# Performance work log

Hardware: AMD Instinct MI355X
Metric: run time of the kernel (lower is better)

Reference implementation:

```python
"""Hybrid decoder trunk: 4 layers, YOCO-style dual path.

Layers 0..DEPTH//2-1 (mixer A): sandwich-normed token-mixing sub-layer with three
LongNet dilated sliding-window head groups plus 4 memory cross-attention heads,
then a sandwich-normed SwiGLU FFN.
After the last A layer (including its FFN) one RMSNorm + projection produces all
key/value-side tensors of native sparse attention (compressed-block K/V via a
block MLP, selection-branch K/V, window-branch K/V), shared by every B layer.
Layers DEPTH//2.. (mixer B): NSA heads (compressed, top-k selected, sliding
window, sigmoid-gated) plus 4 memory heads, then SwiGLU FFN, all sandwich-normed.
Inputs: x (BATCH, SEQ, D_MODEL), mem (BATCH, 256, D_MODEL), weights.
Output: (BATCH, SEQ, D_MODEL).
"""
import math
import jax, jax.numpy as jnp
from jax import lax

D_MODEL = 2048
BATCH = 4
SEQ = 2048
DEPTH = 4

HEAD_DIM = D_MODEL // 16
N_MEM = 256
MEM_HEADS = 4
DIL_GROUPS = ((128, 1), (512, 4), (2048, 16))
A_HEADS_PER_GROUP = D_MODEL // 256
A_BLOCK = 128
B_HEADS = 12
B_KV_GROUPS = 4
CMP_LEN = 32
CMP_STRIDE = 16
CMP_HIDDEN = 512
SLC_LEN = 64
SLC_TOPK = 16
SLC_Q_CHUNK = 16
SEL_FORCE = 1e4
WIN_LEN = 512
WIN_BLOCK = 128
D_FF = ((8 * D_MODEL // 3 + 255) // 256) * 256


def rmsnorm(x, g, eps=1e-6):
    xf = x.astype(jnp.float32)
    y = xf * lax.rsqrt(jnp.mean(xf * xf, axis=-1, keepdims=True) + eps)
    return (y * g.astype(jnp.float32)).astype(x.dtype)


def alibi_slopes(n):
    return 2.0 ** (-8.0 * jnp.arange(1, n + 1, dtype=jnp.float32) / n)


def masked_softmax(s, valid):
    """Softmax over last axis with mask; empty rows give zeros. Returns (p, lse)."""
    s = jnp.where(valid, s, -jnp.inf)
    m = jnp.max(s, axis=-1, keepdims=True)
    m = jnp.where(jnp.isfinite(m), m, 0.0)
    e = jnp.where(valid, jnp.exp(s - m), 0.0)
    den = jnp.maximum(jnp.sum(e, axis=-1, keepdims=True), 1e-30)
    return e / den, (m + jnp.log(den))[..., 0]


def banded_attention(q, k, v, slopes, max_dist, blk, pos_scale):
    """Causal banded attention: query t sees keys s with 0 <= t-s <= max_dist.
    q (B,L,H,D); k,v (B,L,G,D), H = G*r; ALiBi distance = (t-s)*pos_scale.
    Returns out (B,L,H,D), lse (B,L,H)."""
    B, L, H, D = q.shape
    G = k.shape[2]
    r = H // G
    nb = -(-L // blk)
    Lp = nb * blk
    n_prev = -(-max_dist // blk)
    qb = jnp.pad(q, ((0, 0), (0, Lp - L), (0, 0), (0, 0))).reshape(B, nb, blk, G, r, D)

    def band(t):
        t = jnp.pad(t, ((0, 0), (n_prev * blk, Lp - L), (0, 0), (0, 0)))
        t = t.reshape(B, nb + n_prev, blk, G, D)
        return jnp.concatenate([t[:, j:j + nb] for j in range(n_prev + 1)], axis=2)

    kb, vb = band(k), band(v)
    s = jnp.einsum('bnqgrd,bnkgd->bngrqk', qb, kb,
                   preferred_element_type=jnp.float32) / math.sqrt(D)
    qpos = jnp.arange(nb)[:, None] * blk + jnp.arange(blk)[None, :]
    kpos = jnp.arange(nb)[:, None] * blk + jnp.arange((n_prev + 1) * blk)[None, :] - n_prev * blk
    dist = qpos[:, :, None] - kpos[:, None, :]
    valid = (dist >= 0) & (dist <= max_dist) & (kpos[:, None, :] >= 0)
    bias = -slopes.reshape(1, G, r, 1, 1) * (dist * pos_scale).astype(jnp.float32)[:, None, None]
    p, lse = masked_softmax(s + bias, valid[:, None, None])
    o = jnp.einsum('bngrqk,bnkgd->bnqgrd', p.astype(v.dtype), vb).reshape(B, Lp, H, D)[:, :L]
    lse = lse.transpose(0, 1, 4, 2, 3).reshape(B, Lp, H)[:, :L]
    return o, lse


def dilated_attention(q, k, v):
    """LongNet mixture of dilations. q,k,v (B,S,3*Hg,D), group-major heads.
    Group g attends to distances 0,d,2d,..,w (keys gathered by stride d);
    head j of every group merged with weights softmax_g(lse). Returns (B,S,Hg,D)."""
    B, S, _, D = q.shape
    Hg = A_HEADS_PER_GROUP
    slopes = alibi_slopes(len(DIL_GROUPS) * Hg)
    outs, lses = [], []
    for gi, (w, d) in enumerate(DIL_GROUPS):
        sl = slice(gi * Hg, (gi + 1) * Hg)

        def to_cls(t):
            return t.reshape(B, S // d, d, Hg, D).transpose(0, 2, 1, 3, 4).reshape(B * d, S // d, Hg, D)

        o, lse = banded_attention(to_cls(q[:, :, sl]), to_cls(k[:, :, sl]), to_cls(v[:, :, sl]),
                                  slopes[sl], w // d, A_BLOCK, d)
        outs.append(o.reshape(B, d, S // d, Hg, D).transpose(0, 2, 1, 3, 4).reshape(B, S, Hg, D))
        lses.append(lse.reshape(B, d, S // d, Hg).transpose(0, 2, 1, 3).reshape(B, S, Hg))
    alpha = jax.nn.softmax(jnp.stack(lses, 0), axis=0)
    o = jnp.sum(alpha[..., None] * jnp.stack(outs, 0).astype(jnp.float32), axis=0)
    return o.astype(q.dtype)


def memory_attention(q, mem_n, w_kv):
    """q (B,S,MEM_HEADS,D) cross-attends the 256 memory tokens."""
    B, M, _ = mem_n.shape
    kv = (mem_n @ w_kv).reshape(B, M, 2, MEM_HEADS, HEAD_DIM)
    s = jnp.einsum('bshd,bmhd->bhsm', q, kv[:, :, 0],
                   preferred_element_type=jnp.float32) / math.sqrt(HEAD_DIM)
    p = jax.nn.softmax(s, axis=-1)
    return jnp.einsum('bhsm,bmhd->bshd', p.astype(q.dtype), kv[:, :, 1])


def compress_blocks(kr, pe, w1, w2):
    """kr (B,S,G,D) -> compressed tokens (B,N,G,D); MLP over each block of CMP_LEN
    keys (stride CMP_STRIDE) with intra-block position embedding pe (CMP_LEN,D)."""
    B, S, G, D = kr.shape
    n = (S - CMP_LEN) // CMP_STRIDE + 1
    idx = jnp.arange(n)[:, None] * CMP_STRIDE + jnp.arange(CMP_LEN)[None, :]
    blk = kr[:, idx] + pe[:, None, :].astype(kr.dtype)
    blk = blk.transpose(0, 1, 3, 2, 4).reshape(B, n, G, CMP_LEN * D)
    return jax.nn.gelu(blk @ w1) @ w2


def nsa_shared_kv(h, g, w, pe, wk1, wk2, wv1, wv2):
    """All key/value-side NSA tensors, computed once from the stream h."""
    B, S, _ = h.shape
    kv = (rmsnorm(h, g) @ w).reshape(B, S, 6, B_KV_GROUPS, HEAD_DIM)
    kc = compress_blocks(kv[:, :, 0], pe[0], wk1, wk2)
    vc = compress_blocks(kv[:, :, 1], pe[1], wv1, wv2)
    return kc, vc, kv[:, :, 2], kv[:, :, 3], kv[:, :, 4], kv[:, :, 5]


def selected_attention(qg, ks, vs, sel, slopes):
    """qg (B,S,G,r,D); ks,vs (B,S,G,D); sel (B,S,G,k) selected block ids."""
    B, S, G, r, D = qg.shape
    kk = sel.shape[-1]
    n_sel = S // SLC_LEN
    kb = ks.reshape(B, n_sel, SLC_LEN, G, D).transpose(0, 3, 1, 2, 4)
    vb = vs.reshape(B, n_sel, SLC_LEN, G, D).transpose(0, 3, 1, 2, 4)
    C = min(SLC_Q_CHUNK, S)
    nC = S // C
    q_ch = qg.reshape(B, nC, C, G, r, D).transpose(1, 0, 2, 3, 4, 5)
    s_ch = sel.reshape(B, nC, C, G, kk).transpose(1, 0, 2, 3, 4)
    t_ch = jnp.arange(S).reshape(nC, C)
    bi = jnp.arange(B)[:, None, None, None]
    gi = jnp.arange(G)[None, None, :, None]
    sl = slopes.reshape(G, r)

    def one(args):
        qc, sc, tc = args
        kg = kb[bi, gi, sc]
        vg = vb[bi, gi, sc]
        s = jnp.einsum('bcgrd,bcgkld->bcgrkl', qc, kg,
                       preferred_element_type=jnp.float32) / math.sqrt(D)
        kpos = sc[..., None] * SLC_LEN + jnp.arange(SLC_LEN)
        dist = tc[None, :, None, None, None] - kpos
        bias = -sl[None, None, :, :, None, None] * dist[:, :, :, None].astype(jnp.float32)
        p, _ = masked_softmax((s + bias).reshape(B, C, G, r, kk * SLC_LEN),
                              (dist >= 0).reshape(B, C, G, 1, kk * SLC_LEN))
        p = p.reshape(B, C, G, r, kk, SLC_LEN)
        return jnp.einsum('bcgrkl,bcgkld->bcgrd', p.astype(vg.dtype), vg)

    o = lax.map(one, (q_ch, s_ch, t_ch))
    return o.transpose(1, 0, 2, 3, 4, 5).reshape(B, S, G * r, D)


def nsa_attention(q, gates, shared):
    """q (B,S,H,D); gates (B,S,H,3) in (0,1). Returns (B,S,H,D)."""
    kc, vc, ks, vs, kw, vw = shared
    B, S, H, D = q.shape
    G = B_KV_GROUPS
    r = H // G
    slopes = alibi_slopes(H)
    sl = slopes.reshape(G, r)
    qg = q.reshape(B, S, G, r, D)
    t = jnp.arange(S)
    n_cmp = kc.shape[1]
    cend = jnp.arange(n_cmp) * CMP_STRIDE + CMP_LEN - 1
    dist_c = t[:, None] - cend[None, :]
    s = jnp.einsum('bsgrd,bngd->bsgrn', qg, kc,
                   preferred_element_type=jnp.float32) / math.sqrt(D)
    bias = -sl[None, :, :, None] * dist_c[:, None, None, :].astype(jnp.float32)
    p_c, _ = masked_softmax(s + bias, (dist_c >= 0)[:, None, None, :])
    o_cmp = jnp.einsum('bsgrn,bngd->bsgrd', p_c.astype(vc.dtype), vc).reshape(B, S, H, D)
    n_sel = S // SLC_LEN
    cs = jnp.arange(n_cmp) * CMP_STRIDE
    ss = jnp.arange(n_sel) * SLC_LEN
    ov = jnp.clip(jnp.minimum(cs[:, None] + CMP_LEN, ss[None, :] + SLC_LEN)
                  - jnp.maximum(cs[:, None], ss[None, :]), 0).astype(jnp.float32) / CMP_LEN
    imp = jnp.einsum('bsgrn,nj->bsgj', p_c, ov)
    jb = jnp.arange(n_sel)[None, :]
    cur = (t // SLC_LEN)[:, None]
    forced = (jb == 0) | (jb == cur) | (jb == cur - 1)
    imp = jnp.where(forced[:, None], SEL_FORCE, jnp.where((jb > cur)[:, None], -SEL_FORCE, imp))
    _, sel = lax.top_k(imp, min(SLC_TOPK, n_sel))
    o_slc = selected_attention(qg, ks, vs, sel, slopes)
    o_win, _ = banded_attention(q, kw, vw, slopes, WIN_LEN - 1, WIN_BLOCK, 1)
    o = (gates[..., 0:1] * o_cmp.astype(jnp.float32) + gates[..., 1:2] * o_slc.astype(jnp.float32)
         + gates[..., 2:3] * o_win.astype(jnp.float32))
    return o.astype(q.dtype)


def mixer_a(u, mem_n, w_in, w_mem_kv, w_out):
    B, S, _ = u.shape
    na = len(DIL_GROUPS) * A_HEADS_PER_GROUP
    proj = u @ w_in
    qkv = proj[..., :3 * na * HEAD_DIM].reshape(B, S, 3, na, HEAD_DIM)
    mq = proj[..., 3 * na * HEAD_DIM:].reshape(B, S, MEM_HEADS, HEAD_DIM)
    o_dil = dilated_attention(qkv[:, :, 0], qkv[:, :, 1], qkv[:, :, 2])
    o_mem = memory_attention(mq, mem_n, w_mem_kv)
    return jnp.concatenate([o_dil.reshape(B, S, -1), o_mem.reshape(B, S, -1)], axis=-1) @ w_out


def mixer_b(u, mem_n, shared, w_in, w_mem_kv, w_out):
    B, S, _ = u.shape
    qd = B_HEADS * HEAD_DIM
    proj = u @ w_in
    q = proj[..., :qd].reshape(B, S, B_HEADS, HEAD_DIM)
    gates = jax.nn.sigmoid(proj[..., qd:qd + 3 * B_HEADS].astype(jnp.float32)).reshape(B, S, B_HEADS, 3)
    mq = proj[..., qd + 3 * B_HEADS:].reshape(B, S, MEM_HEADS, HEAD_DIM)
    o_nsa = nsa_attention(q, gates, shared)
    o_mem = memory_attention(mq, mem_n, w_mem_kv)
    return jnp.concatenate([o_nsa.reshape(B, S, -1), o_mem.reshape(B, S, -1)], axis=-1) @ w_out


def swiglu(u, w_gu, w_down):
    gu = u @ w_gu
    return (jax.nn.silu(gu[..., :D_FF]) * gu[..., D_FF:]) @ w_down


def setup_inputs(seed: int = 0) -> dict:
    key = jax.random.key(seed)
    ks = jax.random.split(key, 17)
    n_a = DEPTH // 2
    n_b = DEPTH - n_a
    na = len(DIL_GROUPS) * A_HEADS_PER_GROUP
    a_cols = 3 * na * HEAD_DIM + MEM_HEADS * HEAD_DIM
    b_cols = B_HEADS * HEAD_DIM + 3 * B_HEADS + MEM_HEADS * HEAD_DIM
    a_out_in = A_HEADS_PER_GROUP * HEAD_DIM + MEM_HEADS * HEAD_DIM
    b_out_in = B_HEADS * HEAD_DIM + MEM_HEADS * HEAD_DIM
    f = jnp.float32

    def w(k, shape, fan_in):
        return jax.random.normal(k, shape, f) * fan_in ** -0.5

    return {
        "x": jax.random.normal(ks[0], (BATCH, SEQ, D_MODEL), f),
        "mem": jax.random.normal(ks[1], (BATCH, N_MEM, D_MODEL), f),
        "norm_g": 1.0 + 0.01 * jax.random.normal(ks[2], (DEPTH, 5, D_MODEL), f),
        "a_w_in": w(ks[3], (n_a, D_MODEL, a_cols), D_MODEL),
        "a_w_out": w(ks[4], (n_a, a_out_in, D_MODEL), a_out_in),
        "b_w_in": w(ks[5], (n_b, D_MODEL, b_cols), D_MODEL),
        "b_w_out": w(ks[6], (n_b, b_out_in, D_MODEL), b_out_in),
        "mem_w_kv": w(ks[7], (DEPTH, D_MODEL, 2 * MEM_HEADS * HEAD_DIM), D_MODEL),
        "ffn_w_gu": w(ks[8], (DEPTH, D_MODEL, 2 * D_FF), D_MODEL),
        "ffn_w_down": w(ks[9], (DEPTH, D_FF, D_MODEL), D_FF),
        "kv_norm_g": 1.0 + 0.01 * jax.random.normal(ks[10], (D_MODEL,), f),
        "kv_w": w(ks[11], (D_MODEL, 6 * B_KV_GROUPS * HEAD_DIM), D_MODEL),
        "cmp_pe": 0.02 * jax.random.normal(ks[12], (2, CMP_LEN, HEAD_DIM), f),
        "cmp_wk1": w(ks[13], (CMP_LEN * HEAD_DIM, CMP_HIDDEN), CMP_LEN * HEAD_DIM),
        "cmp_wk2": w(ks[14], (CMP_HIDDEN, HEAD_DIM), CMP_HIDDEN),
        "cmp_wv1": w(ks[15], (CMP_LEN * HEAD_DIM, CMP_HIDDEN), CMP_LEN * HEAD_DIM),
        "cmp_wv2": w(ks[16], (CMP_HIDDEN, HEAD_DIM), CMP_HIDDEN),
    }


def reference(x, mem, norm_g, a_w_in, a_w_out, b_w_in, b_w_out, mem_w_kv, ffn_w_gu,
              ffn_w_down, kv_norm_g, kv_w, cmp_pe, cmp_wk1, cmp_wk2, cmp_wv1, cmp_wv2):
    n_a = DEPTH // 2
    shared = None
    for l in range(DEPTH):
        g = norm_g[l]
        mem_n = rmsnorm(mem, g[4])
        u = rmsnorm(x, g[0])
        if l < n_a:
            o = mixer_a(u, mem_n, a_w_in[l], mem_w_kv[l], a_w_out[l])
        else:
            if l == n_a:
                shared = nsa_shared_kv(x, kv_norm_g, kv_w, cmp_pe, cmp_wk1, cmp_wk2, cmp_wv1, cmp_wv2)
            o = mixer_b(u, mem_n, shared, b_w_in[l - n_a], mem_w_kv[l], b_w_out[l - n_a])
        x = x + rmsnorm(o, g[1])
        x = x + rmsnorm(swiglu(rmsnorm(x, g[2]), ffn_w_gu[l], ffn_w_down[l]), g[3])
    return x
```

## Files before the change

### kernel.hip

```cpp
#include <hip/hip_runtime.h>
#include <hip/hip_cooperative_groups.h>
#include <cstdio>
#include <cstring>
namespace cg = cooperative_groups;
#define REP_P0 1
#define REP_GEMM 1
#define REP_ATT 1
#define REP_SYNC 1

#define LAS __attribute__((address_space(3)))
typedef unsigned short bf16_t;
typedef short bf16x8 __attribute__((ext_vector_type(8)));
typedef float f32x4 __attribute__((ext_vector_type(4)));
typedef float f32x2 __attribute__((ext_vector_type(2)));
typedef unsigned u32x4 __attribute__((ext_vector_type(4)));
typedef unsigned u32x2 __attribute__((ext_vector_type(2)));
typedef __bf16 bf16x2_t __attribute__((ext_vector_type(2)));

constexpr int D_MODEL = 2048, NTOK = 8192, SEQ = 2048, NBATCH = 4, DFF = 5632, HD = 128;
constexpr int A_COLS = 9728, B_COLS_SRC = 2084, B_COLS = 2304, NCMP = 127;
constexpr int NWAVES = 8, NTHREADS = 512;
constexpr int LDS_MAIN = 131072; constexpr int LDS_BYTES = LDS_MAIN + 64;

constexpr size_t SZ_WAIN = (size_t)A_COLS * 2048 * 2, SZ_WAOUT = (size_t)2048 * 1536 * 2, SZ_WBIN = (size_t)B_COLS * 2048 * 2, SZ_WBOUT = (size_t)2048 * 2048 * 2;
constexpr size_t SZ_WGU = (size_t)11264 * 2048 * 2, SZ_WDOWN = (size_t)2048 * 5632 * 2, SZ_WC1 = (size_t)512 * 4096 * 2, SZ_WC2 = (size_t)256 * 512 * 2;
constexpr size_t WS_WAIN = 0;
constexpr size_t WS_WAOUT = WS_WAIN + 2 * SZ_WAIN;
constexpr size_t WS_WBIN = WS_WAOUT + 2 * SZ_WAOUT;
constexpr size_t WS_WBOUT = WS_WBIN + 2 * SZ_WBIN;
constexpr size_t WS_WMEM = WS_WBOUT + 2 * SZ_WBOUT;
constexpr size_t WS_WGU = WS_WMEM + (size_t)4096 * 2048 * 2;
constexpr size_t WS_WDOWN = WS_WGU + 4 * SZ_WGU;
constexpr size_t WS_WKV = WS_WDOWN + 4 * SZ_WDOWN;
constexpr size_t WS_WC1 = WS_WKV + (size_t)3072 * 2048 * 2;
constexpr size_t WS_WC2 = WS_WC1 + 2 * SZ_WC1;
constexpr size_t WS_PROJ = WS_WC2 + 2 * SZ_WC2;
constexpr size_t WS_OBUF = WS_PROJ + (size_t)NTOK * A_COLS * 2;
constexpr size_t WS_XH = WS_OBUF + (size_t)NTOK * 2048 * 4;
constexpr size_t WS_CAT = WS_XH + (size_t)NTOK * 2048 * 2;
constexpr size_t WS_KVS = WS_CAT + (size_t)NTOK * 2048 * 2;
constexpr size_t WS_MEMKV = WS_KVS + (size_t)NTOK * 3072 * 2;
constexpr size_t WS_MEMHAT = WS_MEMKV + (size_t)1024 * 4096 * 2;
constexpr size_t WS_HID = WS_MEMHAT + (size_t)1024 * 2048 * 2;
constexpr size_t WS_KCV = WS_HID + (size_t)2 * 2048 * 512 * 2;
constexpr size_t WS_SEL = WS_KCV + (size_t)2 * 2048 * 256 * 2;
constexpr size_t WS_BAR = WS_SEL + (size_t)NTOK * 4 * 4;
constexpr size_t WS_BAR_BYTES = 16384;
constexpr size_t WS_END = WS_BAR + WS_BAR_BYTES;

#define LDS_WAIT() asm volatile("s_waitcnt lgkmcnt(0)" ::: "memory")
__device__ __forceinline__ unsigned f2bf(float f) { unsigned u = __builtin_bit_cast(unsigned, f); return (u + 0x7fffu + ((u >> 16) & 1u)) >> 16; }
__device__ __forceinline__ unsigned pk2(float lo, float hi) { const f32x2 v = {lo, hi}; return __builtin_bit_cast(unsigned, __builtin_convertvector(v, bf16x2_t)); }
__device__ __forceinline__ float bflo(unsigned w) { return __builtin_bit_cast(float, w << 16); }
__device__ __forceinline__ float bfhi(unsigned w) { return __builtin_bit_cast(float, w & 0xffff0000u); }
__device__ __forceinline__ float wave_sum(float v) {
#pragma unroll
    for (int o = 1; o < 64; o <<= 1) v += __shfl_xor(v, o);
    return v;
}
__device__ __forceinline__ float wave_max(float v) {
#pragma unroll
    for (int o = 1; o < 64; o <<= 1) v = fmaxf(v, __shfl_xor(v, o));
    return v;
}


#define XB_TMO      128
#define XB_XCNT(j)  (256  + 64 * (j))
#define XB_XSUB(j)  (1280 + 64 * (j))
#define XB_XGEN(j)  (2304 + 64 * (j))
#define XB_TOP      3328
#define XB_TOPGEN   3392
#define XCD_BAR_WORDS 3456
#define XB_SPIN_CAP (1u << 18)
__device__ __forceinline__ unsigned xb_ld(unsigned* p)              { return __hip_atomic_load(p, __ATOMIC_RELAXED, __HIP_MEMORY_SCOPE_AGENT); }
__device__ __forceinline__ unsigned xb_add(unsigned* p, unsigned v) { return __hip_atomic_fetch_add(p, v, __ATOMIC_RELAXED, __HIP_MEMORY_SCOPE_AGENT); }
__device__ __forceinline__ unsigned xb_xcc_id() { return (unsigned)__builtin_amdgcn_s_getreg((3 << 11) | 20) & 0xFu; }
#define XB_SPIN(cond, bar) do { unsigned _sp = 0; while (cond) { __builtin_amdgcn_s_sleep(1); \
    if ((++_sp & 255u) == 0u) { if (xb_ld(&(bar)[XB_TMO])) break; if (_sp > XB_SPIN_CAP) { atomicAdd(&(bar)[XB_TMO], 1u); break; } } } } while (0)
struct XcdBarrier { unsigned* bar; unsigned x; volatile LAS unsigned* st; };
__device__ __forceinline__ XcdBarrier xcd_barrier_post(unsigned* bar, volatile LAS unsigned* st) {
    XcdBarrier b; b.bar = bar; b.x = xb_xcc_id(); b.st = st;
    if (threadIdx.x == 0) (void)xb_add(&bar[XB_XCNT(b.x)], 1u);
    return b;
}
__device__ __forceinline__ void xcd_barrier_complete(unsigned* bar, unsigned x, unsigned& nloc, unsigned& nx) {
    const unsigned G = gridDim.x * gridDim.y * gridDim.z;
    unsigned sum, cnt, mine, sp = 0u;
    for (;;) {
        sum = 0u; cnt = 0u; mine = 0u;
#pragma unroll
        for (unsigned j = 0; j < 16; ++j) { const unsigned c = xb_ld(&bar[XB_XCNT(j)]); sum += c; cnt += (c > 0u) ? 1u : 0u; mine = (j == x) ? c : mine; }
        if (sum == G) break;
        __builtin_amdgcn_s_sleep(1);
        if ((++sp & 255u) == 0u) { if (xb_ld(&bar[XB_TMO])) break; if (sp > XB_SPIN_CAP) { atomicAdd(&bar[XB_TMO], 1u); break; } }
    }
    nloc = mine > 0u ? mine : 1u; nx = cnt > 0u ? cnt : 1u;
}
__device__ __forceinline__ void xcd_barrier(const XcdBarrier& b) {
    asm volatile("s_waitcnt vmcnt(0)" ::: "memory");
    __syncthreads();
    if (threadIdx.x == 0) {
        unsigned* bar = b.bar;
        __builtin_amdgcn_s_waitcnt(0);
        unsigned nloc = b.st[0], nx = b.st[1];
        if (nloc == 0u) { xcd_barrier_complete(bar, b.x, nloc, nx); b.st[0] = nloc; b.st[1] = nx; }
        const unsigned old = xb_add(&bar[XB_XSUB(b.x)], 1u);
        const unsigned gen = old / nloc;
        if (old + 1u == (gen + 1u) * nloc) {
            __builtin_amdgcn_fence(__ATOMIC_RELEASE, "agent");
            asm volatile("s_waitcnt vmcnt(0)" ::: "memory");
            const unsigned og = xb_add(&bar[XB_TOP], 1u);
            const unsigned tg = og / nx;
            if (og + 1u == (tg + 1u) * nx) xb_add(&bar[XB_TOPGEN], 1u);
            else XB_SPIN(xb_ld(&bar[XB_TOPGEN]) == tg, bar);
            __builtin_amdgcn_fence(__ATOMIC_ACQUIRE, "agent");
            xb_add(&bar[XB_XGEN(b.x)], 1u);
            asm volatile("s_waitcnt vmcnt(0)" ::: "memory");
        } else {
            XB_SPIN(xb_ld(&bar[XB_XGEN(b.x)]) == gen, bar);
            __builtin_amdgcn_fence(__ATOMIC_ACQUIRE, "agent");
            asm volatile("s_waitcnt vmcnt(0)" ::: "memory");
        }
    }
    __syncthreads();
}

namespace pg8 {
constexpr int BM = 256, BK = 64, HALF = 128, HTB = HALF * BK * 2, STAGE_BYTES = 8 * HTB, NXCD = 8, WGM = 8;
__device__ __forceinline__ int lds_byte(int r, int c) { const int st = (r >> 4) * 2 + (c >> 5), rr = r & 15, cc = c & 31, ob = rr * 64 + cc * 2; return st * 1024 + (ob ^ (((ob >> 9) & 1) << 5)); }
__device__ __forceinline__ void stage_rc(int b, int& R, int& C) { const int st = b / 1024, sb = b % 1024, swz = sb ^ (((sb >> 9) & 1) << 5); R = (st >> 1) * 16 + swz / 64; C = (st & 1) * 32 + (swz % 64) / 2; }
__device__ __forceinline__ int perm32(int rho) { const int n = rho >> 4, i = rho & 15; return 8 * (i >> 2) + 4 * n + (i & 3); }
struct Unit { int pm, pn; };
struct Gemm { const bf16_t* A; const bf16_t* Bt; int M, N, K; };
struct StaticOrder {
    int nM, nN, nwg, G, c;
    __device__ void init(int M, int N, int G_, int c_) { nM = M / BM; nN = N / BM; nwg = nM * nN; G = G_; c = c_; }
    __device__ bool next(int i, Unit& u) const {
        const long L = (long)i * G + c; if (L >= nwg) return false;
        int wgid = (int)L; { const int q = nwg / NXCD, r = nwg % NXCD, xcd = wgid % NXCD, off = wgid / NXCD; wgid = (xcd < r ? xcd * (q + 1) : r * (q + 1) + (xcd - r) * q) + off; }
        const int nig = WGM * nN, gid = wgid / nig, fm = gid * WGM, gsz = (nM - fm) < WGM ? (nM - fm) : WGM;
        u.pm = fm + ((wgid % nig) % gsz); u.pn = (wgid % nig) / gsz; return true;
    }
    __device__ __forceinline__ void a_ready(const Unit&) const {}
    __device__ __forceinline__ void done(const Unit&) const {}
};
__device__ __forceinline__ unsigned cvt_pk_bf16(float lo, float hi) { const f32x2 v = {lo, hi}; return __builtin_bit_cast(unsigned, __builtin_convertvector(v, bf16x2_t)); }

struct EpiF32 {
    static constexpr bool PERM = false;
    float* C; int ldc;
    __device__ __forceinline__ void operator()(const f32x4 (&acc)[2][2][4][2], const Unit& u, int wr, int wc, int fr, int fq) const {
        const int row0 = u.pm * BM + wr * 64 + fr, col0 = u.pn * BM + wc * 32 + 4 * fq;
#pragma unroll
        for (int ai = 0; ai < 2; ++ai)
#pragma unroll
            for (int m = 0; m < 4; ++m) { float* rowp = C + (size_t)(row0 + ai * HALF + m * 16) * ldc + col0;
#pragma unroll
                for (int bj = 0; bj < 2; ++bj)
#pragma unroll
                    for (int n = 0; n < 2; ++n) *(f32x4*)(rowp + bj * HALF + n * 16) = acc[ai][bj][m][n]; }
    }
};
__device__ __forceinline__ float gelu_tanh(float x) { const float t = 1.5957691216f * (x + 0.044715f * x * x * x); return x / (1.0f + __expf(-t)); }
template <int ACT  > struct EpiBf16 {
    static constexpr bool PERM = true;
    bf16_t* O; int ldc;
    __device__ __forceinline__ void operator()(const f32x4 (&acc)[2][2][4][2], const Unit& u, int wr, int wc, int fr, int fq) const {
        const int row0 = u.pm * BM + wr * 64 + fr, col0 = u.pn * BM + wc * 32 + 8 * fq;
#pragma unroll
        for (int ai = 0; ai < 2; ++ai)
#pragma unroll
            for (int m = 0; m < 4; ++m) { bf16_t* rowp = O + (size_t)(row0 + ai * HALF + m * 16) * ldc + col0;
#pragma unroll
                for (int bj = 0; bj < 2; ++bj) { f32x4 v0 = acc[ai][bj][m][0], v1 = acc[ai][bj][m][1];
                    if (ACT == 1) {
#pragma unroll
                        for (int j = 0; j < 4; ++j) { v0[j] = gelu_tanh(v0[j]); v1[j] = gelu_tanh(v1[j]); } }
                    u32x4 w; w.x = cvt_pk_bf16(v0[0], v0[1]); w.y = cvt_pk_bf16(v0[2], v0[3]); w.z = cvt_pk_bf16(v1[0], v1[1]); w.w = cvt_pk_bf16(v1[2], v1[3]);
                    *(u32x4*)(rowp + bj * HALF) = w; } }
    }
};
struct EpiSwiGLU {
    static constexpr bool PERM = true;
    bf16_t* O; int ldc;
    __device__ __forceinline__ void operator()(const f32x4 (&acc)[2][2][4][2], const Unit& u, int wr, int wc, int fr, int fq) const {
        const int row0 = u.pm * BM + wr * 64 + fr, col0 = u.pn * HALF + wc * 32 + 8 * fq;
#pragma unroll
        for (int ai = 0; ai < 2; ++ai)
#pragma unroll
            for (int m = 0; m < 4; ++m) { bf16_t* rowp = O + (size_t)(row0 + ai * HALF + m * 16) * ldc + col0;
                f32x4 v0, v1;
#pragma unroll
                for (int j = 0; j < 4; ++j) { const float g0 = acc[ai][0][m][0][j], g1 = acc[ai][0][m][1][j];
                    v0[j] = g0 / (1.0f + __expf(-g0)) * acc[ai][1][m][0][j]; v1[j] = g1 / (1.0f + __expf(-g1)) * acc[ai][1][m][1][j]; }
                u32x4 w; w.x = cvt_pk_bf16(v0[0], v0[1]); w.y = cvt_pk_bf16(v0[2], v0[3]); w.z = cvt_pk_bf16(v1[0], v1[1]); w.w = cvt_pk_bf16(v1[2], v1[3]);
                *(u32x4*)rowp = w; }
    }
};

template <class Epi, class Sched>
__device__ __forceinline__ void gemm_phase(LAS unsigned char* lds, const Gemm g, const Sched& S, const Epi& E) {
    int tid_ = threadIdx.x; asm volatile("" : "+v"(tid_));
    const int tid = tid_, wid = __builtin_amdgcn_readfirstlane(tid >> 6), lane = tid & 63, wr = wid >> 2, wc = wid & 3, fr = lane & 15, fq = lane >> 4;
    const int K = g.K, nt = K / BK;
    unsigned voffA[2], voffB[2];
#pragma unroll
    for (int i = 0; i < 2; ++i) { int R, C; stage_rc(tid * 16 + i * 8192, R, C); const int Rb = Epi::PERM ? ((R & ~31) + perm32(R & 31)) : R;
        voffA[i] = (unsigned)(R * K + C) * 2u; voffB[i] = (unsigned)(Rb * K + C) * 2u; }
    const size_t kstep = (size_t)(BK * 2);
    const size_t hstep = (size_t)HALF * K * 2;
    const size_t tstep = 2 * hstep;
    const unsigned ldsw = (unsigned)wid * 1024u;
    const int aoff = lds_byte(wr * 64 + fr, fq * 8), boff = lds_byte(wc * 32 + fr, fq * 8);
#define PG8_SA(b, h) (((b) * 2 + (h)) * HTB)
#define PG8_SB(b, h) ((4 + (b) * 2 + (h)) * HTB)
#define PG8_STAGE(bufoff, gbase, voff) do { _Pragma("unroll") for (int _i = 0; _i < 2; ++_i) \
        __builtin_amdgcn_global_load_lds((const unsigned*)((const char*)(gbase) + (voff)[_i]), (LAS unsigned*)(lds + (bufoff) + ldsw + _i * 8192), 16, 0, 0); } while (0)
#define PG8_LDA(dst, b, h) do { _Pragma("unroll") for (int m = 0; m < 4; ++m) _Pragma("unroll") for (int k = 0; k < 2; ++k) dst[m][k] = *(const LAS bf16x8*)(lds + PG8_SA(b, h) + aoff + m * 2048 + k * 1024); } while (0)
#define PG8_LDB(dst, b, h) do { _Pragma("unroll") for (int n = 0; n < 2; ++n) _Pragma("unroll") for (int k = 0; k < 2; ++k) dst[n][k] = *(const LAS bf16x8*)(lds + PG8_SB(b, h) + boff + n * 2048 + k * 1024); } while (0)
#define PG8_MMA(ai, bj, At, Bt) do { __builtin_amdgcn_s_setprio(1); _Pragma("unroll") for (int m = 0; m < 4; ++m) _Pragma("unroll") for (int n = 0; n < 2; ++n) _Pragma("unroll") for (int k = 0; k < 2; ++k) \
        acc[ai][bj][m][n] = __builtin_amdgcn_mfma_f32_16x16x32_bf16(Bt[n][k], At[m][k], acc[ai][bj][m][n], 0, 0, 0); __builtin_amdgcn_s_setprio(0); } while (0)
#define PG8_WAIT_V(n) asm volatile("s_waitcnt vmcnt(" #n ")" ::: "memory")
#define PG8_WAIT_L(n) asm volatile("s_waitcnt lgkmcnt(" #n ")" ::: "memory")
#define PG8_BAR __builtin_amdgcn_s_barrier()
#define PG8_SCHED __builtin_amdgcn_sched_barrier(0)
    Unit cur, nxt; int ui = 0;
    if (!S.next(0, cur)) return;
    f32x4 acc[2][2][4][2];
#pragma unroll
    for (int a = 0; a < 2; ++a)
#pragma unroll
        for (int b = 0; b < 2; ++b)
#pragma unroll
            for (int m = 0; m < 4; ++m)
#pragma unroll
                for (int n = 0; n < 2; ++n) acc[a][b][m][n] = (f32x4){0.f, 0.f, 0.f, 0.f};
    bf16x8 At[4][2], B0[2][2], B1[2][2];
    const char* cA = (const char*)g.A + (size_t)cur.pm * tstep; const char* cB = (const char*)g.Bt + (size_t)cur.pn * tstep;
    S.a_ready(cur);
    PG8_STAGE(PG8_SB(0, 0), cB, voffB); PG8_STAGE(PG8_SA(0, 0), cA, voffA); PG8_STAGE(PG8_SB(0, 1), cB + hstep, voffB); PG8_STAGE(PG8_SA(0, 1), cA + hstep, voffA);
    if (wr == 1) PG8_BAR;
    PG8_WAIT_V(4); PG8_BAR;
    PG8_STAGE(PG8_SB(1, 0), cB + kstep, voffB); PG8_STAGE(PG8_SA(1, 0), cA + kstep, voffA); PG8_STAGE(PG8_SB(1, 1), cB + hstep + kstep, voffB);
    PG8_WAIT_V(6); PG8_BAR;
    for (;;) {
        const bool has_next = S.next(ui + 1, nxt);
        const char* nA = has_next ? (const char*)g.A + (size_t)nxt.pm * tstep : cA; const char* nB = has_next ? (const char*)g.Bt + (size_t)nxt.pn * tstep : cB;
        for (int t = 0; t < nt; t += 2) {
            const bool last = (t == nt - 2);
            const char* a1 = cA + (size_t)(t + 1) * kstep;
            const char* a2 = last ? nA : cA + (size_t)(t + 2) * kstep; const char* b2 = last ? nB : cB + (size_t)(t + 2) * kstep;
            const char* a3 = a2 + kstep; const char* b3 = b2 + kstep;
            if (last && has_next) S.a_ready(nxt);
            PG8_LDB(B0, 0, 0); PG8_SCHED; PG8_LDA(At, 0, 0); PG8_STAGE(PG8_SA(1, 1), a1 + hstep, voffA);
            PG8_WAIT_L(8); PG8_BAR; PG8_WAIT_L(0); PG8_MMA(0, 0, At, B0); PG8_BAR; PG8_SCHED;
            PG8_LDB(B1, 0, 1); PG8_STAGE(PG8_SB(0, 0), b2, voffB);
            PG8_BAR; PG8_WAIT_L(0); PG8_MMA(0, 1, At, B1); PG8_BAR;
            PG8_LDA(At, 0, 1); PG8_STAGE(PG8_SA(0, 0), a2, voffA);
            PG8_BAR; PG8_WAIT_L(0); PG8_MMA(1, 0, At, B0); PG8_BAR; PG8_SCHED;
            PG8_STAGE(PG8_SB(0, 1), b2 + hstep, voffB);
            PG8_WAIT_V(6); PG8_BAR; PG8_MMA(1, 1, At, B1); PG8_BAR;
            PG8_LDB(B0, 1, 0); PG8_SCHED; PG8_LDA(At, 1, 0); PG8_STAGE(PG8_SA(0, 1), a2 + hstep, voffA);
            PG8_WAIT_L(8); PG8_BAR; PG8_WAIT_L(0); PG8_MMA(0, 0, At, B0); PG8_BAR; PG8_SCHED;
            PG8_LDB(B1, 1, 1); PG8_STAGE(PG8_SB(1, 0), b3, voffB);
            PG8_BAR; PG8_WAIT_L(0); PG8_MMA(0, 1, At, B1); PG8_BAR;
            PG8_LDA(At, 1, 1); PG8_STAGE(PG8_SA(1, 0), a3, voffA);
            PG8_BAR; PG8_WAIT_L(0); PG8_MMA(1, 0, At, B0); PG8_BAR; PG8_SCHED;
            PG8_STAGE(PG8_SB(1, 1), b3 + hstep, voffB);
            PG8_WAIT_V(6); PG8_BAR; PG8_MMA(1, 1, At, B1); PG8_BAR;
        }
        E(acc, cur, wr, wc, fr, fq); S.done(cur);
        if (!has_next) break;
#pragma unroll
        for (int a = 0; a < 2; ++a)
#pragma unroll
            for (int b = 0; b < 2; ++b)
#pragma unroll
                for (int m = 0; m < 4; ++m)
#pragma unroll
                    for (int n = 0; n < 2; ++n) acc[a][b][m][n] = (f32x4){0.f, 0.f, 0.f, 0.f};
        cur = nxt; cA = nA; cB = nB; ++ui;
    }
    PG8_WAIT_V(0);
    if (wr == 0) PG8_BAR;
    PG8_BAR;
#undef PG8_SA
#undef PG8_SB
#undef PG8_STAGE
#undef PG8_LDA
#undef PG8_LDB
#undef PG8_MMA
#undef PG8_WAIT_V
#undef PG8_WAIT_L
#undef PG8_BAR
#undef PG8_SCHED
}
}

struct JobDesc { unsigned long long in_off, dst_off; int in_idx, gain_idx, gain_off, ldw, col0, ncols, K, nrows, mode, pad; };
constexpr int MAXJOBS = 32;
struct Params { const float* in[17]; float* out; unsigned char* ws; JobDesc jobs[MAXJOBS]; int njobs, pad; };
enum { I_X = 0, I_MEM, I_NORMG, I_AWIN, I_AWOUT, I_BWIN, I_BWOUT, I_MEMWKV, I_WGU, I_WDOWN, I_KVNG, I_KVW, I_PE, I_WK1, I_WK2, I_WV1, I_WV2 };

struct ConvJob { const float* W; const float* gain; bf16_t* dst; int ldw, col0, ncols, K, nrows, mode; };
__device__ __forceinline__ bool conv_get(const Params& p, int j, ConvJob& J) {
    if (j >= p.njobs) return false;
    const JobDesc& d = p.jobs[j];
    J.W = p.in[d.in_idx] + d.in_off; J.gain = d.gain_idx >= 0 ? p.in[d.gain_idx] + d.gain_off : nullptr; J.dst = (bf16_t*)(p.ws + d.dst_off);
    J.ldw = d.ldw; J.col0 = d.col0; J.ncols = d.ncols; J.K = d.K; J.nrows = d.nrows; J.mode = d.mode;
    return true;
}
__device__ __forceinline__ void conv_load(const ConvJob& J, int it, int nblk, int lane, f32x4 (&v)[8], float (&gv)[8]) {
    const int kb = it / nblk, nb = it - kb * nblk, k0 = 64 * kb, n = 32 * nb + 4 * (lane & 7), kr = lane >> 3;
    const bool ok = n < J.ncols;
    const int sc = J.mode == 1 ? (((n >> 7) & 1) * 5632 + (n >> 8) * 128 + (n & 127)) : (J.col0 + n);
    const float* src = J.W + (size_t)(k0 + kr) * J.ldw + sc;
#pragma unroll
    for (int i = 0; i < 8; ++i) { v[i] = ok ? *(const f32x4*)(src + (size_t)(8 * i) * J.ldw) : (f32x4){0.f, 0.f, 0.f, 0.f}; gv[i] = J.gain ? J.gain[k0 + kr + 8 * i] : 1.0f; }
}
__device__ __forceinline__ void conv_run(const ConvJob& J, LAS float* scr, int gw, int ngw, int lane) {
    const int nblk = J.nrows / 32, kblk = J.K / 64, items = nblk * kblk;
    const int c4 = lane & 7, kr = lane >> 3, rn = lane & 31, half = lane >> 5;
    f32x4 cur[8], nxt[8]; float gc[8], gn[8];
    int it = gw;
    if (it < items) conv_load(J, it, nblk, lane, cur, gc);
    for (; it < items; it += ngw) {
        const bool more = it + ngw < items;
        if (more) conv_load(J, it + ngw, nblk, lane, nxt, gn);
        const int kb = it / nblk, nb = it - kb * nblk, k0 = 64 * kb, n0 = 32 * nb;
#pragma unroll
        for (int i = 0; i < 8; ++i) *(LAS f32x4*)(scr + (kr + 8 * i) * 36 + 4 * c4) = cur[i] * gc[i];
        LDS_WAIT();
#pragma unroll
        for (int i = 0; i < 4; ++i) { const int c = 2 * i + half; const LAS float* t = scr + (8 * c) * 36 + rn;
            u32x4 o; o.x = pk2(t[0 * 36], t[1 * 36]); o.y = pk2(t[2 * 36], t[3 * 36]); o.z = pk2(t[4 * 36], t[5 * 36]); o.w = pk2(t[6 * 36], t[7 * 36]);
            *(u32x4*)(J.dst + (size_t)(n0 + rn) * J.K + k0 + 8 * c) = o; }
        LDS_WAIT();
        if (more) {
#pragma unroll
            for (int i = 0; i < 8; ++i) { cur[i] = nxt[i]; gc[i] = gn[i]; } }
    }
}

__device__ __forceinline__ void rms_row(const float* xrow, bf16_t* orow, float* copy, int lane) {
    const f32x4* xr = (const f32x4*)xrow + lane;
    f32x4 v[8]; float s = 0.f;
#pragma unroll
    for (int j = 0; j < 8; ++j) { v[j] = xr[64 * j]; s += (v[j].x * v[j].x + v[j].y * v[j].y) + (v[j].z * v[j].z + v[j].w * v[j].w); }
    const float rs = rsqrtf(wave_sum(s) * (1.f / 2048.f) + 1e-6f);
    u32x2* o8 = (u32x2*)orow + lane;
#pragma unroll
    for (int j = 0; j < 8; ++j) { u32x2 w; w.x = pk2(v[j].x * rs, v[j].y * rs); w.y = pk2(v[j].z * rs, v[j].w * rs); o8[64 * j] = w; }
    if (copy) { f32x4* c4 = (f32x4*)copy + lane;
#pragma unroll
        for (int j = 0; j < 8; ++j) c4[64 * j] = v[j]; }
}
__device__ __forceinline__ void rowop_row(float* xrow, const float* orow, const float* gain, bf16_t* hrow, int lane) {
    const f32x4* o4 = (const f32x4*)orow + lane; f32x4* x4 = (f32x4*)xrow + lane; const f32x4* g4 = (const f32x4*)gain + lane;
    f32x4 o[8]; float s = 0.f;
#pragma unroll
    for (int j = 0; j < 8; ++j) { o[j] = o4[64 * j]; s += (o[j].x * o[j].x + o[j].y * o[j].y) + (o[j].z * o[j].z + o[j].w * o[j].w); }
    const float rs = rsqrtf(wave_sum(s) * (1.f / 2048.f) + 1e-6f);
    float s2 = 0.f;
#pragma unroll
    for (int j = 0; j < 8; ++j) { const f32x4 g = g4[64 * j]; f32x4 x = x4[64 * j]; x = x + o[j] * rs * g; x4[64 * j] = x; o[j] = x; s2 += (x.x * x.x + x.y * x.y) + (x.z * x.z + x.w * x.w); }
    const float rs2 = rsqrtf(wave_sum(s2) * (1.f / 2048.f) + 1e-6f);
    u32x2* o8 = (u32x2*)hrow + lane;
#pragma unroll
    for (int j = 0; j < 8; ++j) { u32x2 w; w.x = pk2(o[j].x * rs2, o[j].y * rs2); w.y = pk2(o[j].z * rs2, o[j].w * rs2); o8[64 * j] = w; }
}

__device__ __forceinline__ float dot128(const bf16_t* kp, const LAS float* qs) {
    const u32x4* k4 = (const u32x4*)kp; float s = 0.f;
#pragma unroll 4
    for (int c = 0; c < 16; ++c) { const u32x4 w = k4[c]; const f32x4 a = *(const LAS f32x4*)(qs + 8 * c), b = *(const LAS f32x4*)(qs + 8 * c + 4);
        s += bflo(w.x) * a.x + bfhi(w.x) * a.y + bflo(w.y) * a.z + bfhi(w.y) * a.w + bflo(w.z) * b.x + bfhi(w.z) * b.y + bflo(w.w) * b.z + bfhi(w.w) * b.w; }
    return s;
}
__device__ __forceinline__ void load_q(const bf16_t* q, LAS float* qs, int lane) {
    const unsigned w = *(const unsigned*)(q + 2 * lane);
    LDS_WAIT();
    qs[2 * lane] = bflo(w) * 0.08838834764831845f; qs[2 * lane + 1] = bfhi(w) * 0.08838834764831845f;
    LDS_WAIT();
}
template <class KF>
__device__ __forceinline__ void attn_wave(const KF& kf, int nkeys, const LAS float* qs, LAS float* sc, int lane, float& o0, float& o1, float& mOut, float& denOut) {
    float m = -INFINITY;
    for (int base = 0; base < nkeys; base += 64) {
        const int i = base + lane; float s = -INFINITY;
        if (i < nkeys) { const bf16_t* kp; const bf16_t* vp; float bias; if (kf(i, kp, vp, bias)) s = dot128(kp, qs) + bias; sc[i] = s; }
        m = fmaxf(m, s);
    }
    m = wave_max(m); if (m == -INFINITY) m = 0.f;
    LDS_WAIT();
    float sum = 0.f;
    for (int i = lane; i < nkeys; i += 64) { const float s = sc[i]; const float e = (s == -INFINITY) ? 0.f : __expf(s - m); sc[i] = e; sum += e; }
    sum = wave_sum(sum); const float den = fmaxf(sum, 1e-30f);
    LDS_WAIT();
    float a0 = 0.f, a1 = 0.f;
#pragma unroll 4
    for (int i = 0; i < nkeys; ++i) { const float pr = sc[i]; const bf16_t* kp; const bf16_t* vp; float bias; kf(i, kp, vp, bias);
        const unsigned w = *(const unsigned*)(vp + 2 * lane); a0 += pr * bflo(w); a1 += pr * bfhi(w); }
    o0 = a0 / den; o1 = a1 / den; mOut = m; denOut = den;
}

__device__ __forceinline__ void mem_attn_item(const bf16_t* proj, int ldp, int mqoff, const bf16_t* memkv, int l, bf16_t* cat, int ldc, int memoff, int t, int h, LAS float* qs, LAS float* sc, int lane_) {
    int lane = lane_; asm volatile("" : "+v"(lane));
    const int b = t >> 11;
    load_q(proj + (size_t)t * ldp + mqoff + h * HD, qs, lane);
    const bf16_t* kb = memkv + (size_t)(b * 256) * 4096 + l * 1024 + h * HD;
    auto kf = [&](int i, const bf16_t*& kp, const bf16_t*& vp, float& bias) { kp = kb + (size_t)i * 4096; vp = kp + 512; bias = 0.f; return true; };
    float o0, o1, m, den; attn_wave(kf, 256, qs, sc, lane, o0, o1, m, den);
    *(unsigned*)(cat + (size_t)t * ldc + memoff + h * HD + 2 * lane) = pk2(o0, o1);
}
__device__ __forceinline__ void atta_item(const bf16_t* proj, bf16_t* cat, int t, int j, LAS float* qs, LAS float* sc, int lane_) {
    int lane = lane_; asm volatile("" : "+v"(lane));
    const int b = t >> 11, s = t & 2047;
    float og0[3], og1[3], lse[3];
#pragma unroll
    for (int gi = 0; gi < 3; ++gi) {
        const int d = gi == 0 ? 1 : (gi == 1 ? 4 : 16), hh = gi * 8 + j;
        const float slope = exp2f(-8.0f * (float)(hh + 1) / 24.0f);
        load_q(proj + (size_t)t * A_COLS + hh * HD, qs, lane);
        const bf16_t* kbase = proj + (size_t)(b * SEQ) * A_COLS + 3072 + hh * HD;
        auto kf = [&](int i, const bf16_t*& kp, const bf16_t*& vp, float& bias) { const int sp = s - i * d; const int spc = sp < 0 ? 0 : sp;
            kp = kbase + (size_t)spc * A_COLS; vp = kp + 3072; bias = -slope * (float)(i * d); return sp >= 0; };
        float m, den; attn_wave(kf, 129, qs, sc, lane, og0[gi], og1[gi], m, den);
        lse[gi] = m + __logf(den);
    }
    const float mx = fmaxf(lse[0], fmaxf(lse[1], lse[2]));
    const float e0 = __expf(lse[0] - mx), e1 = __expf(lse[1] - mx), e2 = __expf(lse[2] - mx), inv = 1.0f / (e0 + e1 + e2);
    const float r0 = (e0 * og0[0] + e1 * og0[1] + e2 * og0[2]) * inv, r1 = (e0 * og1[0] + e1 * og1[1] + e2 * og1[2]) * inv;
    *(unsigned*)(cat + (size_t)t * 1536 + j * HD + 2 * lane) = pk2(r0, r1);
}
__device__ __forceinline__ void attb_item(const bf16_t* proj, const bf16_t* kvs, const bf16_t* kc, const bf16_t* vc, bf16_t* cat, int t, int g, LAS float* qs, LAS float* sc, LAS float* pc, LAS int* blk, int lane_) {
    int lane = lane_; asm volatile("" : "+v"(lane));
    const int b = t >> 11, s = t & 2047, cur = s >> 6;
    float oc0[3], oc1[3];
#pragma unroll
    for (int r = 0; r < 3; ++r) {
        const int h = 3 * g + r; const float slope = exp2f(-8.0f * (float)(h + 1) / 12.0f);
        load_q(proj + (size_t)t * B_COLS + h * HD, qs, lane);
        auto kf = [&](int n, const bf16_t*& kp, const bf16_t*& vp, float& bias) { const int cend = 16 * n + 31; const size_t row = (size_t)((b * NCMP + n) * 4 + g);
            kp = kc + row * 256; vp = vc + row * 256; bias = -slope * (float)(s - cend); return s >= cend; };
        float m, den; attn_wave(kf, NCMP, qs, pc + r * 128, lane, oc0[r], oc1[r], m, den);
        const float inv = 1.0f / den;
        for (int i = lane; i < 128; i += 64) pc[r * 128 + i] = (i < NCMP) ? pc[r * 128 + i] * inv : 0.f;
        LDS_WAIT();
    }
    const int jb = lane & 31;
    float imp = 0.f;
#pragma unroll
    for (int r = 0; r < 3; ++r) { const LAS float* P = pc + r * 128; const int n0 = 4 * jb;
        imp += (n0 >= 1 ? 0.5f * P[n0 - 1] : 0.f) + P[n0] + P[n0 + 1] + P[n0 + 2] + 0.5f * P[n0 + 3]; }
    const bool forced = (jb == 0) || (jb == cur) || (jb == cur - 1);
    imp = forced ? 1e4f : (jb > cur ? -1e4f : imp);
    int rank = 0;
    for (int o = 0; o < 32; ++o) { const float v = __shfl(imp, o); rank += (v > imp || (v == imp && o < jb)) ? 1 : 0; }
    const bool sel = (rank < 16) && (jb <= cur);
    const unsigned mask = (unsigned)(__ballot(sel && lane < 32) & 0xffffffffull);
    const int nsel = __popc(mask);
    if (lane < 16) { int cnt = 0, bsel = 0; for (int jj = 0; jj < 32; ++jj) { if ((mask >> jj) & 1u) { if (cnt == lane) bsel = jj; ++cnt; } } blk[lane] = bsel; }
    LDS_WAIT();
#pragma unroll
    for (int r = 0; r < 3; ++r) {
        const int h = 3 * g + r; const float slope = exp2f(-8.0f * (float)(h + 1) / 12.0f);
        load_q(proj + (size_t)t * B_COLS + h * HD, qs, lane);
        const bf16_t* kvb = kvs + (size_t)(b * SEQ) * 3072 + g * HD;
        auto kfs = [&](int i, const bf16_t*& kp, const bf16_t*& vp, float& bias) { const int sp = 64 * blk[i >> 6] + (i & 63);
            kp = kvb + (size_t)sp * 3072 + 2 * 512; vp = kp + 512; bias = -slope * (float)(s - sp); return sp <= s; };
        float os0, os1, m, den; attn_wave(kfs, nsel * 64, qs, sc, lane, os0, os1, m, den);
        auto kfw = [&](int i, const bf16_t*& kp, const bf16_t*& vp, float& bias) { const int sp = s - i; const int spc = sp < 0 ? 0 : sp;
            kp = kvb + (size_t)spc * 3072 + 4 * 512; vp = kp + 512; bias = -slope * (float)i; return sp >= 0; };
        float ow0, ow1; attn_wave(kfw, 512, qs, sc, lane, ow0, ow1, m, den);
        const bf16_t* gp = proj + (size_t)t * B_COLS + 2048 + h * 3;
        const float g0 = 1.0f / (1.0f + __expf(-bflo((unsigned)gp[0]))), g1 = 1.0f / (1.0f + __expf(-bflo((unsigned)gp[1]))), g2 = 1.0f / (1.0f + __expf(-bflo((unsigned)gp[2])));
        const float r0 = g0 * oc0[r] + g1 * os0 + g2 * ow0, r1 = g0 * oc1[r] + g1 * os1 + g2 * ow1;
        *(unsigned*)(cat + (size_t)t * 2048 + h * HD + 2 * lane) = pk2(r0, r1);
    }
}


typedef short s16x4 __attribute__((ext_vector_type(4)));
constexpr int AT_ROWB = 272, AT_TILEB = 64 * AT_ROWB, AT_STAGEB = 2 * AT_TILEB;
constexpr int AT_AUX = 2 * AT_STAGEB;
constexpr float SCALE2 = 0.12751743f;
constexpr float LOG2E = 1.4426950408889634f, LN2 = 0.6931471805599453f;
struct AttnArgs {
    const bf16_t* q; size_t qstride;
    const bf16_t* k; const bf16_t* v; size_t kvstride;
    unsigned tilemask;
    int nkeys, qpos0, kmul, maxdist;
    float slope2;
};
__device__ __forceinline__ void at_gload(const AttnArgs& A, int kt, int tid, u32x4 (&kr)[2], u32x4 (&vr)[2]) {
#pragma unroll
    for (int i = 0; i < 2; ++i) { const int id = tid + 512 * i, row = id >> 4, c16 = id & 15; const size_t off = (size_t)(64 * kt + row) * A.kvstride + 8 * c16;
        kr[i] = *(const u32x4*)(A.k + off); vr[i] = *(const u32x4*)(A.v + off); }
}
__device__ __forceinline__ void at_lstore(LAS unsigned char* st, int tid, const u32x4 (&kr)[2], const u32x4 (&vr)[2]) {
#pragma unroll
    for (int i = 0; i < 2; ++i) { const int id = tid + 512 * i, row = id >> 4, c16 = id & 15;
        *(LAS u32x4*)(st + row * AT_ROWB + c16 * 16) = kr[i]; *(LAS u32x4*)(st + AT_TILEB + row * AT_ROWB + c16 * 16) = vr[i]; }
}
__device__ __forceinline__ bf16x8 pack8(const f32x4& a, const f32x4& b) {
    u32x4 w; w.x = pg8::cvt_pk_bf16(a[0], a[1]); w.y = pg8::cvt_pk_bf16(a[2], a[3]); w.z = pg8::cvt_pk_bf16(b[0], b[1]); w.w = pg8::cvt_pk_bf16(b[2], b[3]);
    return __builtin_bit_cast(bf16x8, w);
}
__device__ __forceinline__ bf16x8 tr_pair(const LAS unsigned char* p0, const LAS unsigned char* p1) {
    const s16x4 lo = __builtin_amdgcn_ds_read_tr16_b64_v4i16((LAS s16x4*)p0), hi = __builtin_amdgcn_ds_read_tr16_b64_v4i16((LAS s16x4*)p1);
    return __builtin_shufflevector(lo, hi, 0, 1, 2, 3, 4, 5, 6, 7);
}
template <bool USE_SEL>
__device__ __forceinline__ void attn_core(LAS unsigned char* lds, const AttnArgs& A, unsigned selmask, int tid, f32x4 (&o)[8], float& m, float& l) {
    const int lane = tid & 63, wave = tid >> 6, fr = lane & 15, fq = lane >> 4, row = wave * 16 + fr, qpos = A.qpos0 + row;
    bf16x8 qf[4];
    { const bf16_t* qp = A.q + (size_t)row * A.qstride + 8 * fq;
#pragma unroll
      for (int dc = 0; dc < 4; ++dc) qf[dc] = *(const bf16x8*)(qp + 32 * dc); }
    m = -INFINITY; l = 0.f;
#pragma unroll
    for (int db = 0; db < 8; ++db) o[db] = (f32x4){0.f, 0.f, 0.f, 0.f};
    unsigned tm = A.tilemask;
    if (tm == 0u) return;
    u32x4 kr[2], vr[2];
    int kt = __builtin_ctz(tm); tm &= tm - 1;
    at_gload(A, kt, tid, kr, vr); at_lstore(lds, tid, kr, vr); __syncthreads();
    int cur = 0;
    for (;;) {
        const bool has_next = tm != 0u; int ktn = 0;
        if (has_next) { ktn = __builtin_ctz(tm); tm &= tm - 1; at_gload(A, ktn, tid, kr, vr); }
        const LAS unsigned char* st = lds + cur * AT_STAGEB;
        f32x4 s[4];
        { const LAS unsigned char* kbase = st + fr * AT_ROWB + fq * 16;
#pragma unroll
          for (int kb = 0; kb < 4; ++kb) { s[kb] = (f32x4){0.f, 0.f, 0.f, 0.f};
#pragma unroll
              for (int dc = 0; dc < 4; ++dc) { const bf16x8 kf = *(const LAS bf16x8*)(kbase + kb * 16 * AT_ROWB + dc * 64); s[kb] = __builtin_amdgcn_mfma_f32_16x16x32_bf16(kf, qf[dc], s[kb], 0, 0, 0); } } }
        float tmax = -INFINITY;
        const bool tsel = USE_SEL ? (((selmask >> kt) & 1u) != 0u) : true;
#pragma unroll
        for (int kb = 0; kb < 4; ++kb)
#pragma unroll
            for (int e = 0; e < 4; ++e) { const int kidx = 64 * kt + 16 * kb + 4 * fq + e, dist = qpos - A.kmul * kidx;
                const bool valid = tsel && (dist >= 0) && (dist <= A.maxdist) && (kidx < A.nkeys);
                const float x = valid ? (s[kb][e] * SCALE2 - A.slope2 * (float)dist) : -INFINITY; s[kb][e] = x; tmax = fmaxf(tmax, x); }
        tmax = fmaxf(tmax, __shfl_xor(tmax, 16)); tmax = fmaxf(tmax, __shfl_xor(tmax, 32));
        const float mnew = fmaxf(m, tmax), muse = (mnew == -INFINITY) ? 0.f : mnew, alpha = __builtin_amdgcn_exp2f(m - muse);
        m = mnew; l *= alpha;
#pragma unroll
        for (int db = 0; db < 8; ++db) o[db] *= alpha;
#pragma unroll
        for (int kb = 0; kb < 4; ++kb)
#pragma unroll
            for (int e = 0; e < 4; ++e) { const float pv = __builtin_amdgcn_exp2f(s[kb][e] - muse); s[kb][e] = pv; l += pv; }
        { const LAS unsigned char* vbase = st + AT_TILEB + (4 * fq + (fr >> 2)) * AT_ROWB + 8 * (fr & 3);
#pragma unroll
          for (int c = 0; c < 2; ++c) { const bf16x8 pf = pack8(s[2 * c], s[2 * c + 1]);
#pragma unroll
              for (int db = 0; db < 8; ++db) { const bf16x8 vf = tr_pair(vbase + c * 32 * AT_ROWB + db * 32, vbase + c * 32 * AT_ROWB + 16 * AT_ROWB + db * 32);
                  o[db] = __builtin_amdgcn_mfma_f32_16x16x32_bf16(vf, pf, o[db], 0, 0, 0); } } }
        if (has_next) at_lstore(lds + (cur ^ 1) * AT_STAGEB, tid, kr, vr);
        __syncthreads();
        if (!has_next) break;
        kt = ktn; cur ^= 1;
    }
    l += __shfl_xor(l, 16); l += __shfl_xor(l, 32);
}
__device__ __forceinline__ void at_store_o(bf16_t* orow, const f32x4 (&o)[8], float inv, int fq) {
#pragma unroll
    for (int db = 0; db < 8; ++db) { u32x2 w; w.x = pg8::cvt_pk_bf16(o[db][0] * inv, o[db][1] * inv); w.y = pg8::cvt_pk_bf16(o[db][2] * inv, o[db][3] * inv); *(u32x2*)(orow + 16 * db + 4 * fq) = w; }
}
__device__ __forceinline__ void mem_attn_wg(LAS unsigned char* lds, const bf16_t* proj, int ldp, int mqoff, const bf16_t* memkv, int l, bf16_t* cat, int ldc, int memoff, int b, int h, int qb, int tid_) {
    int tid = tid_; asm volatile("" : "+v"(tid));
    const int t0 = b * SEQ + qb * 128;
    AttnArgs A; A.q = proj + (size_t)t0 * ldp + mqoff + h * HD; A.qstride = ldp; A.k = memkv + (size_t)(b * 256) * 4096 + l * 1024 + h * HD; A.v = A.k + 512; A.kvstride = 4096;
    A.tilemask = 0xFu; A.nkeys = 256; A.qpos0 = 1 << 20; A.kmul = 0; A.maxdist = 0x7fffffff; A.slope2 = 0.f;
    f32x4 o[8]; float m, lsum; attn_core<false>(lds, A, 0u, tid, o, m, lsum);
    const int lane = tid & 63, row = (tid >> 6) * 16 + (lane & 15);
    at_store_o(cat + (size_t)(t0 + row) * ldc + memoff + h * HD, o, 1.0f / fmaxf(lsum, 1e-30f), lane >> 4);
}
__device__ __forceinline__ void dil_attn_wg(LAS unsigned char* lds, const bf16_t* proj, bf16_t* og, float* lse, int b, int hh, int x, int tid_) {
    int tid = tid_; asm volatile("" : "+v"(tid));
    const int gi = hh >> 3, j = hh & 7, d = gi == 0 ? 1 : (gi == 1 ? 4 : 16), nqb = 16 / d, r = x / nqb, qb = x % nqb, c0 = qb * 128, L = SEQ / d;
    const float slope = exp2f(-8.0f * (float)(hh + 1) / 24.0f);
    AttnArgs A; A.q = proj + (size_t)(b * SEQ + c0 * d + r) * A_COLS + hh * HD; A.qstride = (size_t)d * A_COLS;
    A.k = proj + (size_t)(b * SEQ + r) * A_COLS + 3072 + hh * HD; A.v = A.k + 3072; A.kvstride = (size_t)d * A_COLS;
    const int ktc = c0 >> 6; A.tilemask = (ktc >= 2 ? (0xFu << (ktc - 2)) : 0x3u); A.nkeys = L; A.qpos0 = c0; A.kmul = 1; A.maxdist = 128; A.slope2 = slope * (float)d * LOG2E;
    f32x4 o[8]; float m, lsum; attn_core<false>(lds, A, 0u, tid, o, m, lsum);
    const int lane = tid & 63, fr = lane & 15, fq = lane >> 4, row = (tid >> 6) * 16 + fr;
    const size_t t = (size_t)b * SEQ + (size_t)(c0 + row) * d + r;
    at_store_o(og + ((size_t)gi * NTOK + t) * 1024 + j * HD, o, 1.0f / fmaxf(lsum, 1e-30f), fq);
    if (fq == 0) lse[((size_t)gi * NTOK + t) * 8 + j] = m * LN2 + __logf(fmaxf(lsum, 1e-30f));
}
__device__ __forceinline__ void cmp_sel_wg(LAS unsigned char* lds, const bf16_t* proj, const bf16_t* kc, const bf16_t* vc, bf16_t* ocmp, unsigned* sel, int b, int g, int qb, int tid_) {
    int tid = tid_; asm volatile("" : "+v"(tid));
    const int lane = tid & 63, wave = tid >> 6, fr = lane & 15, fq = lane >> 4, row = wave * 16 + fr, t0 = b * SEQ + qb * 128, spos_ = qb * 128 + row, cur = spos_ >> 6;
#pragma unroll
    for (int i = 0; i < 4; ++i) { const int id = tid + 512 * i, n = id >> 4, c16 = id & 15; const size_t off = ((size_t)(b * NCMP + n) * 4 + g) * 256 + 8 * c16;
        *(LAS u32x4*)(lds + n * AT_ROWB + c16 * 16) = *(const u32x4*)(kc + off); *(LAS u32x4*)(lds + 2 * AT_TILEB + n * AT_ROWB + c16 * 16) = *(const u32x4*)(vc + off); }
    __syncthreads();
    float imp[8];
#pragma unroll
    for (int kb = 0; kb < 8; ++kb) imp[kb] = 0.f;
    for (int r = 0; r < 3; ++r) {
        const int h = 3 * g + r; const float slope2 = exp2f(-8.0f * (float)(h + 1) / 12.0f) * LOG2E;
        int z = 0; asm volatile("" : "+v"(z));
        const int spos = spos_ + z;
        bf16x8 qf[4];
        { const bf16_t* qp = proj + (size_t)(t0 + row) * B_COLS + h * HD + 8 * fq;
#pragma unroll
          for (int dc = 0; dc < 4; ++dc) qf[dc] = *(const bf16x8*)(qp + 32 * dc); }
        f32x4 s[8];
        { const LAS unsigned char* kbase = lds + fr * AT_ROWB + fq * 16 + z;
#pragma unroll
          for (int kb = 0; kb < 8; ++kb) { s[kb] = (f32x4){0.f, 0.f, 0.f, 0.f};
#pragma unroll
              for (int dc = 0; dc < 4; ++dc) { const bf16x8 kf = *(const LAS bf16x8*)(kbase + kb * 16 * AT_ROWB + dc * 64); s[kb] = __builtin_amdgcn_mfma_f32_16x16x32_bf16(kf, qf[dc], s[kb], 0, 0, 0); } } }
        float tmax = -INFINITY;
#pragma unroll
        for (int kb = 0; kb < 8; ++kb)
#pragma unroll
            for (int e = 0; e < 4; ++e) { const int n = 16 * kb + 4 * fq + e, dist = spos - (16 * n + 31); const bool valid = (dist >= 0) && (n < NCMP);
                const float x = valid ? (s[kb][e] * SCALE2 - slope2 * (float)dist) : -INFINITY; s[kb][e] = x; tmax = fmaxf(tmax, x); }
        tmax = fmaxf(tmax, __shfl_xor(tmax, 16)); tmax = fmaxf(tmax, __shfl_xor(tmax, 32));
        const float muse = (tmax == -INFINITY) ? 0.f : tmax;
        float lsum = 0.f;
#pragma unroll
        for (int kb = 0; kb < 8; ++kb)
#pragma unroll
            for (int e = 0; e < 4; ++e) { const float pv = __builtin_amdgcn_exp2f(s[kb][e] - muse); s[kb][e] = pv; lsum += pv; }
        lsum += __shfl_xor(lsum, 16); lsum += __shfl_xor(lsum, 32);
        const float inv = 1.0f / fmaxf(lsum, 1e-30f);
#pragma unroll
        for (int kb = 0; kb < 8; ++kb) s[kb] *= inv;
#pragma unroll
        for (int kb = 0; kb < 8; ++kb) { const float t1 = __shfl(s[kb][3], (lane - 16) & 63); const float t0v = kb > 0 ? __shfl(s[kb > 0 ? kb - 1 : 0][3], (lane - 16) & 63) : 0.f;
            imp[kb] += s[kb][0] + s[kb][1] + s[kb][2] + 0.5f * s[kb][3] + 0.5f * (fq == 0 ? t0v : t1); }
        f32x4 o[8];
#pragma unroll
        for (int db = 0; db < 8; ++db) o[db] = (f32x4){0.f, 0.f, 0.f, 0.f};
        { const LAS unsigned char* vbase = lds + 2 * AT_TILEB + (4 * fq + (fr >> 2)) * AT_ROWB + 8 * (fr & 3);
#pragma unroll
          for (int c = 0; c < 4; ++c) { const bf16x8 pf = pack8(s[2 * c], s[2 * c + 1]);
#pragma unroll
              for (int db = 0; db < 8; ++db) { const bf16x8 vf = tr_pair(vbase + c * 32 * AT_ROWB + db * 32, vbase + c * 32 * AT_ROWB + 16 * AT_ROWB + db * 32);
                  o[db] = __builtin_amdgcn_mfma_f32_16x16x32_bf16(vf, pf, o[db], 0, 0, 0); } } }
        at_store_o(ocmp + (size_t)(t0 + row) * 1536 + h * HD, o, 1.0f, fq);
    }
    LAS float* rk = (LAS float*)(lds + AT_AUX + wave * 2048) + fr * 32;
    float mine[8];
#pragma unroll
    for (int kb = 0; kb < 8; ++kb) { const int j = 4 * kb + fq; const bool forced = (j == 0) || (j == cur) || (j == cur - 1);
        mine[kb] = forced ? 1e4f : (j > cur ? -1e4f : imp[kb]); rk[j] = mine[kb]; }
    LDS_WAIT();
    int rank[8];
#pragma unroll
    for (int kb = 0; kb < 8; ++kb) rank[kb] = 0;
#pragma unroll
    for (int j4 = 0; j4 < 8; ++j4) { const f32x4 v = *(const LAS f32x4*)(rk + 4 * j4);
#pragma unroll
        for (int e = 0; e < 4; ++e) { const int jj = 4 * j4 + e;
#pragma unroll
            for (int kb = 0; kb < 8; ++kb) { const int j = 4 * kb + fq; rank[kb] += (v[e] > mine[kb] || (v[e] == mine[kb] && jj < j)) ? 1 : 0; } } }
    unsigned bits = 0u;
#pragma unroll
    for (int kb = 0; kb < 8; ++kb) { const int j = 4 * kb + fq; if (rank[kb] < 16 && j <= cur) bits |= 1u << j; }
    bits |= __shfl_xor(bits, 16); bits |= __shfl_xor(bits, 32);
    if (fq == 0) sel[(size_t)(t0 + row) * 4 + g] = bits;
    __syncthreads();
}
__device__ __forceinline__ void nsa_attn_wg(LAS unsigned char* lds, const bf16_t* proj, const bf16_t* kvs, const unsigned* sel, const bf16_t* ocmp, bf16_t* cat, int b, int h, int qb, int tid_) {
    int tid = tid_; asm volatile("" : "+v"(tid));
    const int lane = tid & 63, wave = tid >> 6, fr = lane & 15, fq = lane >> 4, row = wave * 16 + fr, g = h / 3, t0 = b * SEQ + qb * 128;
    const float slope2 = exp2f(-8.0f * (float)(h + 1) / 12.0f) * LOG2E;
    const unsigned selmask = sel[(size_t)(t0 + row) * 4 + g];
    unsigned um = selmask;
#pragma unroll
    for (int o_ = 1; o_ < 64; o_ <<= 1) um |= __shfl_xor(um, o_);
    LAS unsigned* wgw = (LAS unsigned*)(lds + AT_AUX + 8 * 2048);
    if (lane == 0) wgw[wave] = um;
    __syncthreads();
    um = wgw[0] | wgw[1] | wgw[2] | wgw[3] | wgw[4] | wgw[5] | wgw[6] | wgw[7];
    um = __builtin_amdgcn_readfirstlane(um);
    AttnArgs A; A.q = proj + (size_t)t0 * B_COLS + h * HD; A.qstride = B_COLS; A.kvstride = 3072; A.nkeys = SEQ; A.qpos0 = qb * 128; A.kmul = 1; A.slope2 = slope2;
    const bf16_t* kvb = kvs + (size_t)(b * SEQ) * 3072 + g * HD;
    A.k = kvb + 2 * 512; A.v = kvb + 3 * 512; A.maxdist = 0x7fffffff; A.tilemask = um & (0xffffffffu >> (31 - (2 * qb + 1)));
    f32x4 os[8]; float m, lsum; attn_core<true>(lds, A, selmask, tid, os, m, lsum);
    { const float inv = 1.0f / fmaxf(lsum, 1e-30f);
#pragma unroll
      for (int db = 0; db < 8; ++db) os[db] *= inv; }
    A.k = kvb + 4 * 512; A.v = kvb + 5 * 512; A.maxdist = 511;
    { const int k0 = 2 * qb - 8 < 0 ? 0 : 2 * qb - 8, k1 = 2 * qb + 1; A.tilemask = (0xffffffffu >> (31 - k1)) & (0xffffffffu << k0); }
    f32x4 ow[8]; attn_core<false>(lds, A, 0u, tid, ow, m, lsum);
    const float invw = 1.0f / fmaxf(lsum, 1e-30f);
    const bf16_t* gp = proj + (size_t)(t0 + row) * B_COLS + 2048 + h * 3;
    const float g0 = 1.0f / (1.0f + __expf(-bflo((unsigned)gp[0]))), g1 = 1.0f / (1.0f + __expf(-bflo((unsigned)gp[1]))), g2 = invw / (1.0f + __expf(-bflo((unsigned)gp[2])));
    bf16_t* orow = cat + (size_t)(t0 + row) * 2048 + h * HD + 4 * fq; const bf16_t* crow = ocmp + (size_t)(t0 + row) * 1536 + h * HD + 4 * fq;
#pragma unroll
    for (int db = 0; db < 8; ++db) { const u32x2 c = *(const u32x2*)(crow + 16 * db);
        const float r0 = g0 * bflo(c.x) + g1 * os[db][0] + g2 * ow[db][0], r1 = g0 * bfhi(c.x) + g1 * os[db][1] + g2 * ow[db][1];
        const float r2 = g0 * bflo(c.y) + g1 * os[db][2] + g2 * ow[db][2], r3 = g0 * bfhi(c.y) + g1 * os[db][3] + g2 * ow[db][3];
        u32x2 w; w.x = pg8::cvt_pk_bf16(r0, r1); w.y = pg8::cvt_pk_bf16(r2, r3); *(u32x2*)(orow + 16 * db) = w; }
}

__device__ __forceinline__ int opq_tid() { int t = threadIdx.x; asm volatile("" : "+v"(t)); return t; }
__global__ void __launch_bounds__(NTHREADS, 2) mega_fwd(Params p) {
    extern __shared__ __attribute__((aligned(16))) unsigned char lds_raw[];
    LAS unsigned char* lds = (LAS unsigned char*)lds_raw;
    cg::grid_group grid = cg::this_grid();
    const int tid = threadIdx.x, lane = tid & 63, wave = __builtin_amdgcn_readfirstlane(tid >> 6);
    const int G = gridDim.x, bid = blockIdx.x;
    volatile LAS unsigned* bst = (volatile LAS unsigned*)(lds + LDS_MAIN);
    if (tid < 2) bst[tid] = 0u;
    __syncthreads();
    const XcdBarrier gbar = xcd_barrier_post((unsigned*)(p.ws + WS_BAR), bst);
    const int gw = bid * NWAVES + wave, ngw = G * NWAVES;
    unsigned char* ws = p.ws;
    float* X = p.out;
    bf16_t* XH = (bf16_t*)(ws + WS_XH); bf16_t* PROJ = (bf16_t*)(ws + WS_PROJ); float* OBUF = (float*)(ws + WS_OBUF);
    bf16_t* CAT = (bf16_t*)(ws + WS_CAT); bf16_t* KVS = (bf16_t*)(ws + WS_KVS); bf16_t* MEMKV = (bf16_t*)(ws + WS_MEMKV); bf16_t* MEMHAT = (bf16_t*)(ws + WS_MEMHAT);
    bf16_t* OG = (bf16_t*)(ws + WS_KVS); float* LSE = (float*)(ws + WS_HID); unsigned* SEL = (unsigned*)(ws + WS_SEL);
    bf16_t* OCMP = (bf16_t*)(ws + WS_OBUF);
    bf16_t* HID = (bf16_t*)(ws + WS_HID); bf16_t* KCV = (bf16_t*)(ws + WS_KCV); bf16_t* BLK = (bf16_t*)(ws + WS_OBUF);
    LAS float* wscr = (LAS float*)(lds + wave * 16384);
    LAS float* qs = wscr; LAS float* sc = wscr + 128; LAS float* pc = wscr + 128 + 1024; LAS int* blk = (LAS int*)(wscr + 128 + 1024 + 384);

    for (int rep_ = 0; rep_ < REP_P0; ++rep_) {
        ConvJob J;
        for (int j = 0; conv_get(p, j, J); ++j) conv_run(J, wscr, gw, ngw, lane);
        for (int m = gw; m < 1024; m += ngw) rms_row(p.in[I_MEM] + (size_t)m * 2048, MEMHAT + (size_t)m * 2048, nullptr, lane);
        for (int m = gw; m < NTOK; m += ngw) rms_row(p.in[I_X] + (size_t)m * 2048, XH + (size_t)m * 2048, X + (size_t)m * 2048, lane);
    }
    for (int rs_ = 0; rs_ < REP_SYNC; ++rs_) grid.sync();

    for (int l = 0; l < 4; ++l) {
        const bool isA = l < 2;
        for (int jb = 0; jb < 3; ++jb) {
            pg8::Gemm g; bf16_t* O; int ldc; int c = bid;
            if (jb == 0) { g.A = XH; g.M = NTOK; g.K = 2048;
                if (isA) { g.Bt = (const bf16_t*)(ws + WS_WAIN + l * SZ_WAIN); g.N = A_COLS; O = PROJ; ldc = A_COLS; }
                else { g.Bt = (const bf16_t*)(ws + WS_WBIN + (l - 2) * SZ_WBIN); g.N = B_COLS; O = PROJ; ldc = B_COLS; } }
            else if (jb == 1) { if (l != 0) continue; g.A = MEMHAT; g.Bt = (const bf16_t*)(ws + WS_WMEM); g.M = 1024; g.N = 4096; g.K = 2048; O = MEMKV; ldc = 4096; c = (bid + 64) % G; }
            else { if (l != 2) continue; g.A = XH; g.Bt = (const bf16_t*)(ws + WS_WKV); g.M = NTOK; g.N = 3072; g.K = 2048; O = KVS; ldc = 3072; }
            pg8::StaticOrder S; S.init(g.M, g.N, G, c);
            pg8::EpiBf16<0> E{O, ldc};
            for (int rep_ = 0; rep_ < REP_GEMM; ++rep_) pg8::gemm_phase(lds, g, S, E);
        }
        for (int rs_ = 0; rs_ < REP_SYNC; ++rs_) xcd_barrier(gbar);
        if (l == 2) {
            const int lane = opq_tid() & 63;
            for (int it = gw; it < 2 * 2048; it += ngw) {
                const int w = it >> 11, row = it & 2047; bf16_t* dst = BLK + ((size_t)w * 2048 + row) * 4096;
                if (row < NBATCH * NCMP * 4) { const int gg = row & 3, bn = row >> 2, bb = bn / NCMP, n = bn % NCMP;
                    const bf16_t* src = KVS + (size_t)(bb * SEQ + 16 * n) * 3072 + w * 512 + gg * HD; const float* pe = p.in[I_PE] + w * 32 * HD;
                    for (int ll = 0; ll < 32; ++ll) { const unsigned v = *(const unsigned*)(src + (size_t)ll * 3072 + 2 * lane); const f32x2 e = *(const f32x2*)(pe + ll * HD + 2 * lane);
                        *(unsigned*)(dst + ll * HD + 2 * lane) = pk2(bflo(v) + e.x, bfhi(v) + e.y); } }
                else { for (int ll = 0; ll < 32; ++ll) *(unsigned*)(dst + ll * HD + 2 * lane) = 0u; }
            }
            for (int rs_ = 0; rs_ < REP_SYNC; ++rs_) xcd_barrier(gbar);
            for (int w = 0; w < 2; ++w) { pg8::Gemm g{BLK + (size_t)w * 2048 * 4096, (const bf16_t*)(ws + WS_WC1 + w * SZ_WC1), 2048, 512, 4096};
                pg8::StaticOrder S; S.init(2048, 512, G, (bid + 128 * w) % G); pg8::EpiBf16<1> E{HID + (size_t)w * 2048 * 512, 512}; for (int rep_ = 0; rep_ < REP_GEMM; ++rep_) pg8::gemm_phase(lds, g, S, E); }
            for (int rs_ = 0; rs_ < REP_SYNC; ++rs_) xcd_barrier(gbar);
            for (int w = 0; w < 2; ++w) { pg8::Gemm g{HID + (size_t)w * 2048 * 512, (const bf16_t*)(ws + WS_WC2 + w * SZ_WC2), 2048, 256, 512};
                pg8::StaticOrder S; S.init(2048, 256, G, (bid + 128 * w) % G); pg8::EpiBf16<0> E{KCV + (size_t)w * 2048 * 256, 256}; for (int rep_ = 0; rep_ < REP_GEMM; ++rep_) pg8::gemm_phase(lds, g, S, E); }
            for (int rs_ = 0; rs_ < REP_SYNC; ++rs_) xcd_barrier(gbar);
        }
        if (isA) {
            for (int rep_ = 0; rep_ < REP_ATT; ++rep_)
            for (int it = bid; it < 1792; it += G) {
                if (it < 1536) { const int x = it & 15, bh = it >> 4; dil_attn_wg(lds, PROJ, OG, LSE, bh / 24, bh % 24, x, opq_tid()); }
                else { const int u = it - 1536; mem_attn_wg(lds, PROJ, A_COLS, 9216, MEMKV, l, CAT, 1536, 1024, u >> 6, (u >> 4) & 3, u & 15, opq_tid()); }
            }
            for (int rs_ = 0; rs_ < REP_SYNC; ++rs_) xcd_barrier(gbar);
            for (int rep_ = 0; rep_ < REP_ATT; ++rep_)
            for (int it = bid * NTHREADS + opq_tid(); it < NTOK * 8 * 16; it += G * NTHREADS) { const int c8 = it & 15, tj = it >> 4;
                const float l0 = LSE[tj], l1 = LSE[(size_t)NTOK * 8 + tj], l2 = LSE[(size_t)2 * NTOK * 8 + tj], mx = fmaxf(l0, fmaxf(l1, l2));
                float e0 = __expf(l0 - mx), e1 = __expf(l1 - mx), e2 = __expf(l2 - mx); const float inv = 1.0f / (e0 + e1 + e2); e0 *= inv; e1 *= inv; e2 *= inv;
                const u32x4 a = *(const u32x4*)(OG + (size_t)tj * 128 + 8 * c8), bq = *(const u32x4*)(OG + ((size_t)NTOK * 8 + tj) * 128 + 8 * c8), cq = *(const u32x4*)(OG + ((size_t)2 * NTOK * 8 + tj) * 128 + 8 * c8);
                u32x4 w;
                w.x = pk2(e0 * bflo(a.x) + e1 * bflo(bq.x) + e2 * bflo(cq.x), e0 * bfhi(a.x) + e1 * bfhi(bq.x) + e2 * bfhi(cq.x));
                w.y = pk2(e0 * bflo(a.y) + e1 * bflo(bq.y) + e2 * bflo(cq.y), e0 * bfhi(a.y) + e1 * bfhi(bq.y) + e2 * bfhi(cq.y));
                w.z = pk2(e0 * bflo(a.z) + e1 * bflo(bq.z) + e2 * bflo(cq.z), e0 * bfhi(a.z) + e1 * bfhi(bq.z) + e2 * bfhi(cq.z));
                w.w = pk2(e0 * bflo(a.w) + e1 * bflo(bq.w) + e2 * bflo(cq.w), e0 * bfhi(a.w) + e1 * bfhi(bq.w) + e2 * bfhi(cq.w));
                const int t = tj >> 3, j = tj & 7;
                *(u32x4*)(CAT + (size_t)t * 1536 + j * HD + 8 * c8) = w; }
        } else {
            for (int rep_ = 0; rep_ < REP_ATT; ++rep_)
            for (int it = bid; it < 256; it += G) cmp_sel_wg(lds, PROJ, KCV, KCV + (size_t)2048 * 256, OCMP, SEL, it >> 6, (it >> 4) & 3, it & 15, opq_tid());
            for (int rs_ = 0; rs_ < REP_SYNC; ++rs_) xcd_barrier(gbar);
            for (int rep_ = 0; rep_ < REP_ATT; ++rep_)
            for (int kq = bid; kq < 1024; kq += G) {
                const int rnd = kq >> 8, pos = kq & 255, it = rnd * 256 + ((rnd & 1) ? (255 - pos) : pos);
                if (it < 768) { const int qb = 15 - it / 48, bh = it % 48; nsa_attn_wg(lds, PROJ, KVS, SEL, OCMP, CAT, bh / 12, bh % 12, qb, opq_tid()); }
                else { const int u = it - 768; mem_attn_wg(lds, PROJ, B_COLS, 1536, MEMKV, l, CAT, 2048, 1536, u >> 6, (u >> 4) & 3, u & 15, opq_tid()); }
            }
        }
        for (int rs_ = 0; rs_ < REP_SYNC; ++rs_) xcd_barrier(gbar);
        for (int hf = 0; hf < 2; ++hf) {
            if (hf == 1) { pg8::Gemm g{XH, (const bf16_t*)(ws + WS_WGU + l * SZ_WGU), NTOK, 11264, 2048}; pg8::StaticOrder S; S.init(NTOK, 11264, G, bid);
                pg8::EpiSwiGLU E{PROJ, DFF}; for (int rep_ = 0; rep_ < REP_GEMM; ++rep_) pg8::gemm_phase(lds, g, S, E); for (int rs_ = 0; rs_ < REP_SYNC; ++rs_) xcd_barrier(gbar); }
            { pg8::Gemm g; g.M = NTOK; g.N = 2048;
              if (hf == 0) { g.A = CAT; g.K = isA ? 1536 : 2048; g.Bt = isA ? (const bf16_t*)(ws + WS_WAOUT + l * SZ_WAOUT) : (const bf16_t*)(ws + WS_WBOUT + (l - 2) * SZ_WBOUT); }
              else { g.A = PROJ; g.K = DFF; g.Bt = (const bf16_t*)(ws + WS_WDOWN + l * SZ_WDOWN); }
              pg8::StaticOrder S; S.init(NTOK, 2048, G, bid); pg8::EpiF32 E{OBUF, 2048}; for (int rep_ = 0; rep_ < REP_GEMM; ++rep_) pg8::gemm_phase(lds, g, S, E); }
            for (int rs_ = 0; rs_ < REP_SYNC; ++rs_) xcd_barrier(gbar);
            const float* gain = p.in[I_NORMG] + (l * 5 + (hf == 0 ? 1 : 3)) * 2048;
            for (int m = gw; m < NTOK; m += ngw) rowop_row(X + (size_t)m * 2048, OBUF + (size_t)m * 2048, gain, XH + (size_t)m * 2048, opq_tid() & 63);
            for (int rs_ = 0; rs_ < REP_SYNC; ++rs_) xcd_barrier(gbar);
        }
    }
}

extern "C" void kernel_launch(void* const* d_in, const int* in_sizes, int n_in, void* d_out, int out_size, void* d_ws, size_t ws_size, hipStream_t stream) {
    static int grid_blocks = 0;
    if (grid_blocks == 0) {
        if (n_in != 17 || ws_size < WS_END) { fprintf(stderr, "kernel_launch: unexpected n_in %d or ws_size %zu (< %zu)\n", n_in, ws_size, (size_t)WS_END); grid_blocks = -1; return; }
        int dev = 0, cus = 0, per_cu = 0;
        hipGetDevice(&dev);
        hipDeviceGetAttribute(&cus, hipDeviceAttributeMultiprocessorCount, dev);
        hipFuncSetAttribute((const void*)mega_fwd, hipFuncAttributeMaxDynamicSharedMemorySize, LDS_BYTES);
        hipOccupancyMaxActiveBlocksPerMultiprocessor(&per_cu, (const void*)mega_fwd, NTHREADS, LDS_BYTES);
        if (per_cu < 1) per_cu = 1;
        if (per_cu > 1) per_cu = 1;
        grid_blocks = cus * per_cu;
        (void)hipGetLastError();
    }
    if (grid_blocks < 0) return;
    static Params p;
    memset(&p, 0, sizeof(p));
    for (int i = 0; i < 17; ++i) p.in[i] = (const float*)d_in[i];
    p.out = (float*)d_out; p.ws = (unsigned char*)d_ws;
    {
        int n = 0;
        auto add = [&](int in_idx, size_t in_off, int gain_idx, int gain_off, size_t dst_off, int ldw, int col0, int ncols, int K, int nrows, int mode) {
            JobDesc& d = p.jobs[n++]; d.in_idx = in_idx; d.in_off = in_off; d.gain_idx = gain_idx; d.gain_off = gain_off; d.dst_off = dst_off; d.ldw = ldw; d.col0 = col0; d.ncols = ncols; d.K = K; d.nrows = nrows; d.mode = mode; d.pad = 0; };
        for (int l = 0; l < 4; ++l) add(I_WGU, (size_t)l * 2048 * 11264, I_NORMG, (l * 5 + 2) * 2048, WS_WGU + l * SZ_WGU, 11264, 0, 11264, 2048, 11264, 1);
        for (int l = 0; l < 4; ++l) add(I_WDOWN, (size_t)l * 5632 * 2048, -1, 0, WS_WDOWN + l * SZ_WDOWN, 2048, 0, 2048, 5632, 2048, 0);
        for (int l = 0; l < 2; ++l) add(I_AWIN, (size_t)l * 2048 * A_COLS, I_NORMG, (l * 5 + 0) * 2048, WS_WAIN + l * SZ_WAIN, A_COLS, 0, A_COLS, 2048, A_COLS, 0);
        for (int l = 0; l < 2; ++l) add(I_AWOUT, (size_t)l * 1536 * 2048, -1, 0, WS_WAOUT + l * SZ_WAOUT, 2048, 0, 2048, 1536, 2048, 0);
        for (int lb = 0; lb < 2; ++lb) {
            const size_t src = (size_t)lb * 2048 * B_COLS_SRC, dst = WS_WBIN + lb * SZ_WBIN; const int go = ((2 + lb) * 5 + 0) * 2048;
            add(I_BWIN, src, I_NORMG, go, dst, B_COLS_SRC, 0, 1536, 2048, 1536, 0);
            add(I_BWIN, src, I_NORMG, go, dst + (size_t)1536 * 2048 * 2, B_COLS_SRC, 1572, 512, 2048, 512, 0);
            add(I_BWIN, src, I_NORMG, go, dst + (size_t)2048 * 2048 * 2, B_COLS_SRC, 1536, 36, 2048, 256, 0);
        }
        for (int lb = 0; lb < 2; ++lb) add(I_BWOUT, (size_t)lb * 2048 * 2048, -1, 0, WS_WBOUT + lb * SZ_WBOUT, 2048, 0, 2048, 2048, 2048, 0);
        for (int l = 0; l < 4; ++l) add(I_MEMWKV, (size_t)l * 2048 * 1024, I_NORMG, (l * 5 + 4) * 2048, WS_WMEM + (size_t)l * 1024 * 2048 * 2, 1024, 0, 1024, 2048, 1024, 0);
        add(I_KVW, 0, I_KVNG, 0, WS_WKV, 3072, 0, 3072, 2048, 3072, 0);
        add(I_WK1, 0, -1, 0, WS_WC1, 512, 0, 512, 4096, 512, 0);
        add(I_WV1, 0, -1, 0, WS_WC1 + SZ_WC1, 512, 0, 512, 4096, 512, 0);
        add(I_WK2, 0, -1, 0, WS_WC2, 128, 0, 128, 512, 256, 0);
        add(I_WV2, 0, -1, 0, WS_WC2 + SZ_WC2, 128, 0, 128, 512, 256, 0);
        p.njobs = n;
    }
    (void)hipMemsetAsync((char*)d_ws + WS_BAR, 0, WS_BAR_BYTES, stream);
    void* args[] = {&p};
    hipError_t e = hipLaunchCooperativeKernel((const void*)mega_fwd, dim3(grid_blocks), dim3(NTHREADS), args, LDS_BYTES, stream);
    if (e != hipSuccess) fprintf(stderr, "cooperative launch failed: %s (grid %d)\n", hipGetErrorString(e), grid_blocks);
}
```

Measured before the change: 4.674 ms.

## Head-major projection layout, bf16 residual outputs, swizzled attention LDS, wider weight conversion

Several changes land together. Projection GEMM epilogues now write head-major (batch, head, seq, 128) tiles so attention kernels read contiguous per-head rows. The output and FFN-down GEMMs now write bf16 instead of fp32, which halves the traffic the residual row-op reads. The attention core gains V-tile LDS swizzling and per-wave tile skipping for interior and masked tiles. The weight conversion uses 64-wide tiles with an XOR-swizzled scratch and applies the gain after the transpose. Dead wave-level attention helpers are removed and grid.sync is replaced by xcd_barrier, at the cost of bf16 rounding on the residual branch outputs.

Result: faster. 4.534 ms (-3.0%).

```diff
diff --git a/kernel.hip b/kernel.hip
--- a/kernel.hip
+++ b/kernel.hip
@@ -6,6 +6,9 @@
 #define REP_P0 1
 #define REP_GEMM 1
 #define REP_ATT 1
+#define REP_ATTA 1
+#define REP_B1 1
+#define REP_B2 1
 #define REP_SYNC 1
 
 #define LAS __attribute__((address_space(3)))
@@ -166,19 +169,24 @@
 template <int ACT  > struct EpiBf16 {
     static constexpr bool PERM = true;
     bf16_t* O; int ldc;
+    int hm_heads, seq_shift;
     __device__ __forceinline__ void operator()(const f32x4 (&acc)[2][2][4][2], const Unit& u, int wr, int wc, int fr, int fq) const {
         const int row0 = u.pm * BM + wr * 64 + fr, col0 = u.pn * BM + wc * 32 + 8 * fq;
 #pragma unroll
         for (int ai = 0; ai < 2; ++ai)
 #pragma unroll
-            for (int m = 0; m < 4; ++m) { bf16_t* rowp = O + (size_t)(row0 + ai * HALF + m * 16) * ldc + col0;
+            for (int m = 0; m < 4; ++m) { const int row = row0 + ai * HALF + m * 16;
 #pragma unroll
                 for (int bj = 0; bj < 2; ++bj) { f32x4 v0 = acc[ai][bj][m][0], v1 = acc[ai][bj][m][1];
                     if (ACT == 1) {
 #pragma unroll
                         for (int j = 0; j < 4; ++j) { v0[j] = gelu_tanh(v0[j]); v1[j] = gelu_tanh(v1[j]); } }
                     u32x4 w; w.x = cvt_pk_bf16(v0[0], v0[1]); w.y = cvt_pk_bf16(v0[2], v0[3]); w.z = cvt_pk_bf16(v1[0], v1[1]); w.w = cvt_pk_bf16(v1[2], v1[3]);
-                    *(u32x4*)(rowp + bj * HALF) = w; } }
+                    bf16_t* dst;
+                    if (hm_heads > 0) { const int col = col0 + bj * HALF, b = row >> seq_shift, sq = row & ((1 << seq_shift) - 1);
+                        dst = O + ((((size_t)(b * hm_heads + (col >> 7))) << seq_shift) + sq) * 128 + (col & 127); }
+                    else dst = O + (size_t)row * ldc + col0 + bj * HALF;
+                    *(u32x4*)dst = w; } }
     }
 };
 struct EpiSwiGLU {
@@ -311,35 +319,40 @@
     J.ldw = d.ldw; J.col0 = d.col0; J.ncols = d.ncols; J.K = d.K; J.nrows = d.nrows; J.mode = d.mode;
     return true;
 }
-__device__ __forceinline__ void conv_load(const ConvJob& J, int it, int nblk, int lane, f32x4 (&v)[8], float (&gv)[8]) {
-    const int kb = it / nblk, nb = it - kb * nblk, k0 = 64 * kb, n = 32 * nb + 4 * (lane & 7), kr = lane >> 3;
+__device__ __forceinline__ void conv_load(const ConvJob& J, int it, int nblk, int lane, f32x4 (&v)[16]) {
+    const int kb = it / nblk, nb = it - kb * nblk, k0 = 64 * kb, n = 64 * nb + 4 * (lane & 15), kr = lane >> 4;
     const bool ok = n < J.ncols;
     const int sc = J.mode == 1 ? (((n >> 7) & 1) * 5632 + (n >> 8) * 128 + (n & 127)) : (J.col0 + n);
     const float* src = J.W + (size_t)(k0 + kr) * J.ldw + sc;
 #pragma unroll
-    for (int i = 0; i < 8; ++i) { v[i] = ok ? *(const f32x4*)(src + (size_t)(8 * i) * J.ldw) : (f32x4){0.f, 0.f, 0.f, 0.f}; gv[i] = J.gain ? J.gain[k0 + kr + 8 * i] : 1.0f; }
+    for (int i = 0; i < 16; ++i) v[i] = ok ? *(const f32x4*)(src + (size_t)(4 * i) * J.ldw) : (f32x4){0.f, 0.f, 0.f, 0.f};
+}
+__device__ __forceinline__ void conv_emit(const ConvJob& J, LAS float* scr, int it, int nblk, int lane, const f32x4 (&cur)[16]) {
+    const int c4 = lane & 15, kr = lane >> 4, nb8 = lane >> 3, c = lane & 7;
+    const int kb = it / nblk, nb = it - kb * nblk, k0 = 64 * kb, n0 = 64 * nb;
+#pragma unroll
+    for (int i = 0; i < 16; ++i) *(LAS f32x4*)(scr + (kr + 4 * i) * 64 + ((c4 ^ (i >> 1)) << 2)) = cur[i];
+    LDS_WAIT();
+    f32x4 g0 = {1.f, 1.f, 1.f, 1.f}, g1 = {1.f, 1.f, 1.f, 1.f};
+    if (J.gain) { g0 = *(const f32x4*)(J.gain + k0 + 8 * c); g1 = *(const f32x4*)(J.gain + k0 + 8 * c + 4); }
+#pragma unroll
+    for (int j = 0; j < 8; ++j) { const int n = nb8 + 8 * j; const LAS float* t = scr + (8 * c) * 64 + ((((n >> 2) ^ c) << 2) | (n & 3));
+        u32x4 o; o.x = pk2(t[0 * 64] * g0[0], t[1 * 64] * g0[1]); o.y = pk2(t[2 * 64] * g0[2], t[3 * 64] * g0[3]); o.z = pk2(t[4 * 64] * g1[0], t[5 * 64] * g1[1]); o.w = pk2(t[6 * 64] * g1[2], t[7 * 64] * g1[3]);
+        *(u32x4*)(J.dst + (size_t)(n0 + n) * J.K + k0 + 8 * c) = o; }
+    LDS_WAIT();
 }
 __device__ __forceinline__ void conv_run(const ConvJob& J, LAS float* scr, int gw, int ngw, int lane) {
-    const int nblk = J.nrows / 32, kblk = J.K / 64, items = nblk * kblk;
-    const int c4 = lane & 7, kr = lane >> 3, rn = lane & 31, half = lane >> 5;
-    f32x4 cur[8], nxt[8]; float gc[8], gn[8];
+    const int nblk = J.nrows / 64, kblk = J.K / 64, items = nblk * kblk;
+    f32x4 bufA[16], bufB[16];
     int it = gw;
-    if (it < items) conv_load(J, it, nblk, lane, cur, gc);
-    for (; it < items; it += ngw) {
-        const bool more = it + ngw < items;
-        if (more) conv_load(J, it + ngw, nblk, lane, nxt, gn);
-        const int kb = it / nblk, nb = it - kb * nblk, k0 = 64 * kb, n0 = 32 * nb;
-#pragma unroll
-        for (int i = 0; i < 8; ++i) *(LAS f32x4*)(scr + (kr + 8 * i) * 36 + 4 * c4) = cur[i] * gc[i];
-        LDS_WAIT();
-#pragma unroll
-        for (int i = 0; i < 4; ++i) { const int c = 2 * i + half; const LAS float* t = scr + (8 * c) * 36 + rn;
-            u32x4 o; o.x = pk2(t[0 * 36], t[1 * 36]); o.y = pk2(t[2 * 36], t[3 * 36]); o.z = pk2(t[4 * 36], t[5 * 36]); o.w = pk2(t[6 * 36], t[7 * 36]);
-            *(u32x4*)(J.dst + (size_t)(n0 + rn) * J.K + k0 + 8 * c) = o; }
-        LDS_WAIT();
-        if (more) {
-#pragma unroll
-            for (int i = 0; i < 8; ++i) { cur[i] = nxt[i]; gc[i] = gn[i]; } }
+    if (it < items) conv_load(J, it, nblk, lane, bufA);
+    while (it < items) {
+        if (it + ngw < items) conv_load(J, it + ngw, nblk, lane, bufB);
+        conv_emit(J, scr, it, nblk, lane, bufA);
+        it += ngw; if (it >= items) break;
+        if (it + ngw < items) conv_load(J, it + ngw, nblk, lane, bufA);
+        conv_emit(J, scr, it, nblk, lane, bufB);
+        it += ngw;
     }
 }
 
@@ -356,11 +369,11 @@
 #pragma unroll
         for (int j = 0; j < 8; ++j) c4[64 * j] = v[j]; }
 }
-__device__ __forceinline__ void rowop_row(float* xrow, const float* orow, const float* gain, bf16_t* hrow, int lane) {
-    const f32x4* o4 = (const f32x4*)orow + lane; f32x4* x4 = (f32x4*)xrow + lane; const f32x4* g4 = (const f32x4*)gain + lane;
+__device__ __forceinline__ void rowop_row(float* xrow, const bf16_t* orow, const float* gain, bf16_t* hrow, int lane) {
+    const u32x2* o2 = (const u32x2*)orow + lane; f32x4* x4 = (f32x4*)xrow + lane; const f32x4* g4 = (const f32x4*)gain + lane;
     f32x4 o[8]; float s = 0.f;
 #pragma unroll
-    for (int j = 0; j < 8; ++j) { o[j] = o4[64 * j]; s += (o[j].x * o[j].x + o[j].y * o[j].y) + (o[j].z * o[j].z + o[j].w * o[j].w); }
+    for (int j = 0; j < 8; ++j) { const u32x2 w = o2[64 * j]; o[j] = (f32x4){bflo(w.x), bfhi(w.x), bflo(w.y), bfhi(w.y)}; s += (o[j].x * o[j].x + o[j].y * o[j].y) + (o[j].z * o[j].z + o[j].w * o[j].w); }
     const float rs = rsqrtf(wave_sum(s) * (1.f / 2048.f) + 1e-6f);
     float s2 = 0.f;
 #pragma unroll
@@ -370,117 +383,6 @@
 #pragma unroll
     for (int j = 0; j < 8; ++j) { u32x2 w; w.x = pk2(o[j].x * rs2, o[j].y * rs2); w.y = pk2(o[j].z * rs2, o[j].w * rs2); o8[64 * j] = w; }
 }
-
-__device__ __forceinline__ float dot128(const bf16_t* kp, const LAS float* qs) {
-    const u32x4* k4 = (const u32x4*)kp; float s = 0.f;
-#pragma unroll 4
-    for (int c = 0; c < 16; ++c) { const u32x4 w = k4[c]; const f32x4 a = *(const LAS f32x4*)(qs + 8 * c), b = *(const LAS f32x4*)(qs + 8 * c + 4);
-        s += bflo(w.x) * a.x + bfhi(w.x) * a.y + bflo(w.y) * a.z + bfhi(w.y) * a.w + bflo(w.z) * b.x + bfhi(w.z) * b.y + bflo(w.w) * b.z + bfhi(w.w) * b.w; }
-    return s;
-}
-__device__ __forceinline__ void load_q(const bf16_t* q, LAS float* qs, int lane) {
-    const unsigned w = *(const unsigned*)(q + 2 * lane);
-    LDS_WAIT();
-    qs[2 * lane] = bflo(w) * 0.08838834764831845f; qs[2 * lane + 1] = bfhi(w) * 0.08838834764831845f;
-    LDS_WAIT();
-}
-template <class KF>
-__device__ __forceinline__ void attn_wave(const KF& kf, int nkeys, const LAS float* qs, LAS float* sc, int lane, float& o0, float& o1, float& mOut, float& denOut) {
-    float m = -INFINITY;
-    for (int base = 0; base < nkeys; base += 64) {
-        const int i = base + lane; float s = -INFINITY;
-        if (i < nkeys) { const bf16_t* kp; const bf16_t* vp; float bias; if (kf(i, kp, vp, bias)) s = dot128(kp, qs) + bias; sc[i] = s; }
-        m = fmaxf(m, s);
-    }
-    m = wave_max(m); if (m == -INFINITY) m = 0.f;
-    LDS_WAIT();
-    float sum = 0.f;
-    for (int i = lane; i < nkeys; i += 64) { const float s = sc[i]; const float e = (s == -INFINITY) ? 0.f : __expf(s - m); sc[i] = e; sum += e; }
-    sum = wave_sum(sum); const float den = fmaxf(sum, 1e-30f);
-    LDS_WAIT();
-    float a0 = 0.f, a1 = 0.f;
-#pragma unroll 4
-    for (int i = 0; i < nkeys; ++i) { const float pr = sc[i]; const bf16_t* kp; const bf16_t* vp; float bias; kf(i, kp, vp, bias);
-        const unsigned w = *(const unsigned*)(vp + 2 * lane); a0 += pr * bflo(w); a1 += pr * bfhi(w); }
-    o0 = a0 / den; o1 = a1 / den; mOut = m; denOut = den;
-}
-
-__device__ __forceinline__ void mem_attn_item(const bf16_t* proj, int ldp, int mqoff, const bf16_t* memkv, int l, bf16_t* cat, int ldc, int memoff, int t, int h, LAS float* qs, LAS float* sc, int lane_) {
-    int lane = lane_; asm volatile("" : "+v"(lane));
-    const int b = t >> 11;
-    load_q(proj + (size_t)t * ldp + mqoff + h * HD, qs, lane);
-    const bf16_t* kb = memkv + (size_t)(b * 256) * 4096 + l * 1024 + h * HD;
-    auto kf = [&](int i, const bf16_t*& kp, const bf16_t*& vp, float& bias) { kp = kb + (size_t)i * 4096; vp = kp + 512; bias = 0.f; return true; };
-    float o0, o1, m, den; attn_wave(kf, 256, qs, sc, lane, o0, o1, m, den);
-    *(unsigned*)(cat + (size_t)t * ldc + memoff + h * HD + 2 * lane) = pk2(o0, o1);
-}
-__device__ __forceinline__ void atta_item(const bf16_t* proj, bf16_t* cat, int t, int j, LAS float* qs, LAS float* sc, int lane_) {
-    int lane = lane_; asm volatile("" : "+v"(lane));
-    const int b = t >> 11, s = t & 2047;
-    float og0[3], og1[3], lse[3];
-#pragma unroll
-    for (int gi = 0; gi < 3; ++gi) {
-        const int d = gi == 0 ? 1 : (gi == 1 ? 4 : 16), hh = gi * 8 + j;
-        const float slope = exp2f(-8.0f * (float)(hh + 1) / 24.0f);
-        load_q(proj + (size_t)t * A_COLS + hh * HD, qs, lane);
-        const bf16_t* kbase = proj + (size_t)(b * SEQ) * A_COLS + 3072 + hh * HD;
-        auto kf = [&](int i, const bf16_t*& kp, const bf16_t*& vp, float& bias) { const int sp = s - i * d; const int spc = sp < 0 ? 0 : sp;
-            kp = kbase + (size_t)spc * A_COLS; vp = kp + 3072; bias = -slope * (float)(i * d); return sp >= 0; };
-        float m, den; attn_wave(kf, 129, qs, sc, lane, og0[gi], og1[gi], m, den);
-        lse[gi] = m + __logf(den);
-    }
-    const float mx = fmaxf(lse[0], fmaxf(lse[1], lse[2]));
-    const float e0 = __expf(lse[0] - mx), e1 = __expf(lse[1] - mx), e2 = __expf(lse[2] - mx), inv = 1.0f / (e0 + e1 + e2);
-    const float r0 = (e0 * og0[0] + e1 * og0[1] + e2 * og0[2]) * inv, r1 = (e0 * og1[0] + e1 * og1[1] + e2 * og1[2]) * inv;
-    *(unsigned*)(cat + (size_t)t * 1536 + j * HD + 2 * lane) = pk2(r0, r1);
-}
-__device__ __forceinline__ void attb_item(const bf16_t* proj, const bf16_t* kvs, const bf16_t* kc, const bf16_t* vc, bf16_t* cat, int t, int g, LAS float* qs, LAS float* sc, LAS float* pc, LAS int* blk, int lane_) {
-    int lane = lane_; asm volatile("" : "+v"(lane));
-    const int b = t >> 11, s = t & 2047, cur = s >> 6;
-    float oc0[3], oc1[3];
-#pragma unroll
-    for (int r = 0; r < 3; ++r) {
-        const int h = 3 * g + r; const float slope = exp2f(-8.0f * (float)(h + 1) / 12.0f);
-        load_q(proj + (size_t)t * B_COLS + h * HD, qs, lane);
-        auto kf = [&](int n, const bf16_t*& kp, const bf16_t*& vp, float& bias) { const int cend = 16 * n + 31; const size_t row = (size_t)((b * NCMP + n) * 4 + g);
-            kp = kc + row * 256; vp = vc + row * 256; bias = -slope * (float)(s - cend); return s >= cend; };
-        float m, den; attn_wave(kf, NCMP, qs, pc + r * 128, lane, oc0[r], oc1[r], m, den);
-        const float inv = 1.0f / den;
-        for (int i = lane; i < 128; i += 64) pc[r * 128 + i] = (i < NCMP) ? pc[r * 128 + i] * inv : 0.f;
-        LDS_WAIT();
-    }
-    const int jb = lane & 31;
-    float imp = 0.f;
-#pragma unroll
-    for (int r = 0; r < 3; ++r) { const LAS float* P = pc + r * 128; const int n0 = 4 * jb;
-        imp += (n0 >= 1 ? 0.5f * P[n0 - 1] : 0.f) + P[n0] + P[n0 + 1] + P[n0 + 2] + 0.5f * P[n0 + 3]; }
-    const bool forced = (jb == 0) || (jb == cur) || (jb == cur - 1);
-    imp = forced ? 1e4f : (jb > cur ? -1e4f : imp);
-    int rank = 0;
-    for (int o = 0; o < 32; ++o) { const float v = __shfl(imp, o); rank += (v > imp || (v == imp && o < jb)) ? 1 : 0; }
-    const bool sel = (rank < 16) && (jb <= cur);
-    const unsigned mask = (unsigned)(__ballot(sel && lane < 32) & 0xffffffffull);
-    const int nsel = __popc(mask);
-    if (lane < 16) { int cnt = 0, bsel = 0; for (int jj = 0; jj < 32; ++jj) { if ((mask >> jj) & 1u) { if (cnt == lane) bsel = jj; ++cnt; } } blk[lane] = bsel; }
-    LDS_WAIT();
-#pragma unroll
-    for (int r = 0; r < 3; ++r) {
-        const int h = 3 * g + r; const float slope = exp2f(-8.0f * (float)(h + 1) / 12.0f);
-        load_q(proj + (size_t)t * B_COLS + h * HD, qs, lane);
-        const bf16_t* kvb = kvs + (size_t)(b * SEQ) * 3072 + g * HD;
-        auto kfs = [&](int i, const bf16_t*& kp, const bf16_t*& vp, float& bias) { const int sp = 64 * blk[i >> 6] + (i & 63);
-            kp = kvb + (size_t)sp * 3072 + 2 * 512; vp = kp + 512; bias = -slope * (float)(s - sp); return sp <= s; };
-        float os0, os1, m, den; attn_wave(kfs, nsel * 64, qs, sc, lane, os0, os1, m, den);
-        auto kfw = [&](int i, const bf16_t*& kp, const bf16_t*& vp, float& bias) { const int sp = s - i; const int spc = sp < 0 ? 0 : sp;
-            kp = kvb + (size_t)spc * 3072 + 4 * 512; vp = kp + 512; bias = -slope * (float)i; return sp >= 0; };
-        float ow0, ow1; attn_wave(kfw, 512, qs, sc, lane, ow0, ow1, m, den);
-        const bf16_t* gp = proj + (size_t)t * B_COLS + 2048 + h * 3;
-        const float g0 = 1.0f / (1.0f + __expf(-bflo((unsigned)gp[0]))), g1 = 1.0f / (1.0f + __expf(-bflo((unsigned)gp[1]))), g2 = 1.0f / (1.0f + __expf(-bflo((unsigned)gp[2])));
-        const float r0 = g0 * oc0[r] + g1 * os0 + g2 * ow0, r1 = g0 * oc1[r] + g1 * os1 + g2 * ow1;
-        *(unsigned*)(cat + (size_t)t * 2048 + h * HD + 2 * lane) = pk2(r0, r1);
-    }
-}
-
 
 typedef short s16x4 __attribute__((ext_vector_type(4)));
 constexpr int AT_ROWB = 272, AT_TILEB = 64 * AT_ROWB, AT_STAGEB = 2 * AT_TILEB;
@@ -502,7 +404,9 @@
 __device__ __forceinline__ void at_lstore(LAS unsigned char* st, int tid, const u32x4 (&kr)[2], const u32x4 (&vr)[2]) {
 #pragma unroll
     for (int i = 0; i < 2; ++i) { const int id = tid + 512 * i, row = id >> 4, c16 = id & 15;
-        *(LAS u32x4*)(st + row * AT_ROWB + c16 * 16) = kr[i]; *(LAS u32x4*)(st + AT_TILEB + row * AT_ROWB + c16 * 16) = vr[i]; }
+        *(LAS u32x4*)(st + row * AT_ROWB + c16 * 16) = kr[i];
+        const int prow = (row & ~12) | (((row >> 2) & 1) << 3) | (((row >> 3) & 1) << 2), swz = ((prow & 3) << 2) | ((prow >> 2) & 3);
+        *(LAS u32x4*)(st + AT_TILEB + prow * 256 + ((c16 ^ swz) << 4)) = vr[i]; }
 }
 __device__ __forceinline__ bf16x8 pack8(const f32x4& a, const f32x4& b) {
     u32x4 w; w.x = pg8::cvt_pk_bf16(a[0], a[1]); w.y = pg8::cvt_pk_bf16(a[2], a[3]); w.z = pg8::cvt_pk_bf16(b[0], b[1]); w.w = pg8::cvt_pk_bf16(b[2], b[3]);
@@ -514,7 +418,7 @@
 }
 template <bool USE_SEL>
 __device__ __forceinline__ void attn_core(LAS unsigned char* lds, const AttnArgs& A, unsigned selmask, int tid, f32x4 (&o)[8], float& m, float& l) {
-    const int lane = tid & 63, wave = tid >> 6, fr = lane & 15, fq = lane >> 4, row = wave * 16 + fr, qpos = A.qpos0 + row;
+    const int lane = tid & 63, wave = __builtin_amdgcn_readfirstlane(tid >> 6), fr = lane & 15, fq = lane >> 4, row = wave * 16 + fr, qpos = A.qpos0 + row;
     bf16x8 qf[4];
     { const bf16_t* qp = A.q + (size_t)row * A.qstride + 8 * fq;
 #pragma unroll
@@ -524,47 +428,80 @@
     for (int db = 0; db < 8; ++db) o[db] = (f32x4){0.f, 0.f, 0.f, 0.f};
     unsigned tm = A.tilemask;
     if (tm == 0u) return;
-    u32x4 kr[2], vr[2];
-    int kt = __builtin_ctz(tm); tm &= tm - 1;
-    at_gload(A, kt, tid, kr, vr); at_lstore(lds, tid, kr, vr); __syncthreads();
-    int cur = 0;
-    for (;;) {
-        const bool has_next = tm != 0u; int ktn = 0;
-        if (has_next) { ktn = __builtin_ctz(tm); tm &= tm - 1; at_gload(A, ktn, tid, kr, vr); }
-        const LAS unsigned char* st = lds + cur * AT_STAGEB;
+    const int wq0 = A.qpos0 + 16 * wave;
+    const bool nomask = A.kmul == 0;
+    auto tile = [&](const int kt, const LAS unsigned char* st) {
+        const int dlo = wq0 - 64 * kt - 63, dhi = wq0 + 15 - 64 * kt;
+        const bool tsel = USE_SEL ? (((selmask >> kt) & 1u) != 0u) : true;
+        if (!nomask && (dhi < 0 || dlo > A.maxdist || (USE_SEL && !__any(tsel)))) return;
+        const bool interior = nomask || (dlo >= 0 && dhi <= A.maxdist && (!USE_SEL || __all(tsel)));
         f32x4 s[4];
         { const LAS unsigned char* kbase = st + fr * AT_ROWB + fq * 16;
 #pragma unroll
           for (int kb = 0; kb < 4; ++kb) { s[kb] = (f32x4){0.f, 0.f, 0.f, 0.f};
 #pragma unroll
               for (int dc = 0; dc < 4; ++dc) { const bf16x8 kf = *(const LAS bf16x8*)(kbase + kb * 16 * AT_ROWB + dc * 64); s[kb] = __builtin_amdgcn_mfma_f32_16x16x32_bf16(kf, qf[dc], s[kb], 0, 0, 0); } } }
+        const int vq = fr >> 2, vp = fr & 3, vS = (vq << 2) | (2 * (fq & 1) + (fq >> 1)), vx0 = ((vp >> 1) ^ vS) & 1, vS14 = vS & 14;
+        const LAS unsigned char* vbase = st + AT_TILEB + 256 * (8 * (fq & 1) + 4 * (fq >> 1) + vq) + 8 * (vp & 1);
+        bf16x8 vf0[8];
+#pragma unroll
+        for (int db = 0; db < 8; ++db) { const int co = (((2 * db) ^ vS14) | vx0) << 4; vf0[db] = tr_pair(vbase + co, vbase + 16 * 256 + co); }
+        const int D0 = (USE_SEL && !tsel) ? -(1 << 30) : (qpos - 64 * kt - 4 * fq);
+        const float B0 = nomask ? 0.f : -A.slope2 * (float)(qpos - 64 * kt - 4 * fq);
         float tmax = -INFINITY;
-        const bool tsel = USE_SEL ? (((selmask >> kt) & 1u) != 0u) : true;
+        if (interior) {
+#pragma unroll
+            for (int kb = 0; kb < 4; ++kb)
+#pragma unroll
+                for (int e = 0; e < 4; ++e) { const float x = fmaf(s[kb][e], SCALE2, fmaf(A.slope2, (float)(16 * kb + e), B0)); s[kb][e] = x; tmax = fmaxf(tmax, x); }
+        } else {
+#pragma unroll
+            for (int kb = 0; kb < 4; ++kb)
+#pragma unroll
+                for (int e = 0; e < 4; ++e) { const bool valid = (unsigned)(D0 - (16 * kb + e)) <= (unsigned)A.maxdist;
+                    const float x = valid ? fmaf(s[kb][e], SCALE2, fmaf(A.slope2, (float)(16 * kb + e), B0)) : -INFINITY; s[kb][e] = x; tmax = fmaxf(tmax, x); }
+        }
+        tmax = fmaxf(tmax, __shfl_xor(tmax, 16)); tmax = fmaxf(tmax, __shfl_xor(tmax, 32));
+        const float mnew = fmaxf(m, tmax), muse = (mnew == -INFINITY) ? 0.f : mnew;
+        if (!__all(mnew == m)) {
+            const float alpha = __builtin_amdgcn_exp2f(m - muse);
+            l *= alpha;
+#pragma unroll
+            for (int db = 0; db < 8; ++db) o[db] *= alpha;
+        }
+        m = mnew;
 #pragma unroll
         for (int kb = 0; kb < 4; ++kb)
 #pragma unroll
-            for (int e = 0; e < 4; ++e) { const int kidx = 64 * kt + 16 * kb + 4 * fq + e, dist = qpos - A.kmul * kidx;
-                const bool valid = tsel && (dist >= 0) && (dist <= A.maxdist) && (kidx < A.nkeys);
-                const float x = valid ? (s[kb][e] * SCALE2 - A.slope2 * (float)dist) : -INFINITY; s[kb][e] = x; tmax = fmaxf(tmax, x); }
-        tmax = fmaxf(tmax, __shfl_xor(tmax, 16)); tmax = fmaxf(tmax, __shfl_xor(tmax, 32));
-        const float mnew = fmaxf(m, tmax), muse = (mnew == -INFINITY) ? 0.f : mnew, alpha = __builtin_amdgcn_exp2f(m - muse);
-        m = mnew; l *= alpha;
-#pragma unroll
-        for (int db = 0; db < 8; ++db) o[db] *= alpha;
-#pragma unroll
-        for (int kb = 0; kb < 4; ++kb)
-#pragma unroll
             for (int e = 0; e < 4; ++e) { const float pv = __builtin_amdgcn_exp2f(s[kb][e] - muse); s[kb][e] = pv; l += pv; }
-        { const LAS unsigned char* vbase = st + AT_TILEB + (4 * fq + (fr >> 2)) * AT_ROWB + 8 * (fr & 3);
-#pragma unroll
-          for (int c = 0; c < 2; ++c) { const bf16x8 pf = pack8(s[2 * c], s[2 * c + 1]);
-#pragma unroll
-              for (int db = 0; db < 8; ++db) { const bf16x8 vf = tr_pair(vbase + c * 32 * AT_ROWB + db * 32, vbase + c * 32 * AT_ROWB + 16 * AT_ROWB + db * 32);
-                  o[db] = __builtin_amdgcn_mfma_f32_16x16x32_bf16(vf, pf, o[db], 0, 0, 0); } } }
-        if (has_next) at_lstore(lds + (cur ^ 1) * AT_STAGEB, tid, kr, vr);
+        bf16x8 vf1[8];
+#pragma unroll
+        for (int db = 0; db < 8; ++db) { const int co = (((2 * db) ^ vS14) | vx0) << 4; vf1[db] = tr_pair(vbase + 32 * 256 + co, vbase + 48 * 256 + co); }
+        const bf16x8 pf0 = pack8(s[0], s[1]), pf1 = pack8(s[2], s[3]);
+#pragma unroll
+        for (int db = 0; db < 8; ++db) o[db] = __builtin_amdgcn_mfma_f32_16x16x32_bf16(vf0[db], pf0, o[db], 0, 0, 0);
+#pragma unroll
+        for (int db = 0; db < 8; ++db) o[db] = __builtin_amdgcn_mfma_f32_16x16x32_bf16(vf1[db], pf1, o[db], 0, 0, 0);
+    };
+    u32x4 krA[2], vrA[2], krB[2], vrB[2];
+    int k0 = 31 - __builtin_clz(tm); tm &= ~(1u << k0);
+    int k1 = -1; if (tm) { k1 = 31 - __builtin_clz(tm); tm &= ~(1u << k1); }
+    at_gload(A, k0, tid, krA, vrA); if (k1 >= 0) at_gload(A, k1, tid, krB, vrB);
+    at_lstore(lds, tid, krA, vrA); __syncthreads();
+    for (;;) {
+        int k2 = -1; if (tm) { k2 = 31 - __builtin_clz(tm); tm &= ~(1u << k2); }
+        if (k2 >= 0) at_gload(A, k2, tid, krA, vrA);
+        tile(k0, lds);
+        if (k1 >= 0) at_lstore(lds + AT_STAGEB, tid, krB, vrB);
         __syncthreads();
-        if (!has_next) break;
-        kt = ktn; cur ^= 1;
+        if (k1 < 0) break;
+        int k3 = -1; if (tm) { k3 = 31 - __builtin_clz(tm); tm &= ~(1u << k3); }
+        if (k3 >= 0) at_gload(A, k3, tid, krB, vrB);
+        tile(k1, lds + AT_STAGEB);
+        if (k2 >= 0) at_lstore(lds, tid, krA, vrA);
+        __syncthreads();
+        if (k2 < 0) break;
+        k0 = k2; k1 = k3;
     }
     l += __shfl_xor(l, 16); l += __shfl_xor(l, 32);
 }
@@ -572,10 +509,10 @@
 #pragma unroll
     for (int db = 0; db < 8; ++db) { u32x2 w; w.x = pg8::cvt_pk_bf16(o[db][0] * inv, o[db][1] * inv); w.y = pg8::cvt_pk_bf16(o[db][2] * inv, o[db][3] * inv); *(u32x2*)(orow + 16 * db + 4 * fq) = w; }
 }
-__device__ __forceinline__ void mem_attn_wg(LAS unsigned char* lds, const bf16_t* proj, int ldp, int mqoff, const bf16_t* memkv, int l, bf16_t* cat, int ldc, int memoff, int b, int h, int qb, int tid_) {
+__device__ __forceinline__ void mem_attn_wg(LAS unsigned char* lds, const bf16_t* proj, int nh, int mq0, const bf16_t* memkv, int l, bf16_t* cat, int ldc, int memoff, int b, int h, int qb, int tid_) {
     int tid = tid_; asm volatile("" : "+v"(tid));
     const int t0 = b * SEQ + qb * 128;
-    AttnArgs A; A.q = proj + (size_t)t0 * ldp + mqoff + h * HD; A.qstride = ldp; A.k = memkv + (size_t)(b * 256) * 4096 + l * 1024 + h * HD; A.v = A.k + 512; A.kvstride = 4096;
+    AttnArgs A; A.q = proj + ((size_t)(b * nh + mq0 + h) * SEQ + qb * 128) * HD; A.qstride = HD; A.k = memkv + (size_t)(b * 32 + l * 8 + h) * 256 * HD; A.v = A.k + (size_t)4 * 256 * HD; A.kvstride = HD;
     A.tilemask = 0xFu; A.nkeys = 256; A.qpos0 = 1 << 20; A.kmul = 0; A.maxdist = 0x7fffffff; A.slope2 = 0.f;
     f32x4 o[8]; float m, lsum; attn_core<false>(lds, A, 0u, tid, o, m, lsum);
     const int lane = tid & 63, row = (tid >> 6) * 16 + (lane & 15);
@@ -585,8 +522,8 @@
     int tid = tid_; asm volatile("" : "+v"(tid));
     const int gi = hh >> 3, j = hh & 7, d = gi == 0 ? 1 : (gi == 1 ? 4 : 16), nqb = 16 / d, r = x / nqb, qb = x % nqb, c0 = qb * 128, L = SEQ / d;
     const float slope = exp2f(-8.0f * (float)(hh + 1) / 24.0f);
-    AttnArgs A; A.q = proj + (size_t)(b * SEQ + c0 * d + r) * A_COLS + hh * HD; A.qstride = (size_t)d * A_COLS;
-    A.k = proj + (size_t)(b * SEQ + r) * A_COLS + 3072 + hh * HD; A.v = A.k + 3072; A.kvstride = (size_t)d * A_COLS;
+    AttnArgs A; A.q = proj + ((size_t)(b * 76 + hh) * SEQ + c0 * d + r) * HD; A.qstride = (size_t)d * HD;
+    A.k = proj + ((size_t)(b * 76 + 24 + hh) * SEQ + r) * HD; A.v = A.k + (size_t)24 * SEQ * HD; A.kvstride = (size_t)d * HD;
     const int ktc = c0 >> 6; A.tilemask = (ktc >= 2 ? (0xFu << (ktc - 2)) : 0x3u); A.nkeys = L; A.qpos0 = c0; A.kmul = 1; A.maxdist = 128; A.slope2 = slope * (float)d * LOG2E;
     f32x4 o[8]; float m, lsum; attn_core<false>(lds, A, 0u, tid, o, m, lsum);
     const int lane = tid & 63, fr = lane & 15, fq = lane >> 4, row = (tid >> 6) * 16 + fr;
@@ -609,7 +546,7 @@
         int z = 0; asm volatile("" : "+v"(z));
         const int spos = spos_ + z;
         bf16x8 qf[4];
-        { const bf16_t* qp = proj + (size_t)(t0 + row) * B_COLS + h * HD + 8 * fq;
+        { const bf16_t* qp = proj + ((size_t)(b * 18 + h) * SEQ + qb * 128 + row) * HD + 8 * fq;
 #pragma unroll
           for (int dc = 0; dc < 4; ++dc) qf[dc] = *(const bf16x8*)(qp + 32 * dc); }
         f32x4 s[8];
@@ -684,18 +621,19 @@
     __syncthreads();
     um = wgw[0] | wgw[1] | wgw[2] | wgw[3] | wgw[4] | wgw[5] | wgw[6] | wgw[7];
     um = __builtin_amdgcn_readfirstlane(um);
-    AttnArgs A; A.q = proj + (size_t)t0 * B_COLS + h * HD; A.qstride = B_COLS; A.kvstride = 3072; A.nkeys = SEQ; A.qpos0 = qb * 128; A.kmul = 1; A.slope2 = slope2;
-    const bf16_t* kvb = kvs + (size_t)(b * SEQ) * 3072 + g * HD;
-    A.k = kvb + 2 * 512; A.v = kvb + 3 * 512; A.maxdist = 0x7fffffff; A.tilemask = um & (0xffffffffu >> (31 - (2 * qb + 1)));
+    AttnArgs A; A.q = proj + ((size_t)(b * 18 + h) * SEQ + qb * 128) * HD; A.qstride = HD; A.kvstride = HD; A.nkeys = SEQ; A.qpos0 = qb * 128; A.kmul = 1; A.slope2 = slope2;
+    const bf16_t* kvb = kvs + (size_t)(b * 24 + g) * SEQ * HD;
+    constexpr size_t KIND = (size_t)4 * SEQ * HD;
+    A.k = kvb + 2 * KIND; A.v = kvb + 3 * KIND; A.maxdist = 0x7fffffff; A.tilemask = um & (0xffffffffu >> (31 - (2 * qb + 1)));
     f32x4 os[8]; float m, lsum; attn_core<true>(lds, A, selmask, tid, os, m, lsum);
     { const float inv = 1.0f / fmaxf(lsum, 1e-30f);
 #pragma unroll
       for (int db = 0; db < 8; ++db) os[db] *= inv; }
-    A.k = kvb + 4 * 512; A.v = kvb + 5 * 512; A.maxdist = 511;
+    A.k = kvb + 4 * KIND; A.v = kvb + 5 * KIND; A.maxdist = 511;
     { const int k0 = 2 * qb - 8 < 0 ? 0 : 2 * qb - 8, k1 = 2 * qb + 1; A.tilemask = (0xffffffffu >> (31 - k1)) & (0xffffffffu << k0); }
     f32x4 ow[8]; attn_core<false>(lds, A, 0u, tid, ow, m, lsum);
     const float invw = 1.0f / fmaxf(lsum, 1e-30f);
-    const bf16_t* gp = proj + (size_t)(t0 + row) * B_COLS + 2048 + h * 3;
+    const bf16_t* gp = proj + ((size_t)(b * 18 + 16) * SEQ + qb * 128 + row) * HD + h * 3;
     const float g0 = 1.0f / (1.0f + __expf(-bflo((unsigned)gp[0]))), g1 = 1.0f / (1.0f + __expf(-bflo((unsigned)gp[1]))), g2 = invw / (1.0f + __expf(-bflo((unsigned)gp[2])));
     bf16_t* orow = cat + (size_t)(t0 + row) * 2048 + h * HD + 4 * fq; const bf16_t* crow = ocmp + (size_t)(t0 + row) * 1536 + h * HD + 4 * fq;
 #pragma unroll
@@ -716,6 +654,7 @@
     if (tid < 2) bst[tid] = 0u;
     __syncthreads();
     const XcdBarrier gbar = xcd_barrier_post((unsigned*)(p.ws + WS_BAR), bst);
+    grid.sync();
     const int gw = bid * NWAVES + wave, ngw = G * NWAVES;
     unsigned char* ws = p.ws;
     float* X = p.out;
@@ -723,9 +662,9 @@
     bf16_t* CAT = (bf16_t*)(ws + WS_CAT); bf16_t* KVS = (bf16_t*)(ws + WS_KVS); bf16_t* MEMKV = (bf16_t*)(ws + WS_MEMKV); bf16_t* MEMHAT = (bf16_t*)(ws + WS_MEMHAT);
     bf16_t* OG = (bf16_t*)(ws + WS_KVS); float* LSE = (float*)(ws + WS_HID); unsigned* SEL = (unsigned*)(ws + WS_SEL);
     bf16_t* OCMP = (bf16_t*)(ws + WS_OBUF);
+    bf16_t* OBF = (bf16_t*)(ws + WS_OBUF + (size_t)NTOK * 2048 * 2);
     bf16_t* HID = (bf16_t*)(ws + WS_HID); bf16_t* KCV = (bf16_t*)(ws + WS_KCV); bf16_t* BLK = (bf16_t*)(ws + WS_OBUF);
     LAS float* wscr = (LAS float*)(lds + wave * 16384);
-    LAS float* qs = wscr; LAS float* sc = wscr + 128; LAS float* pc = wscr + 128 + 1024; LAS int* blk = (LAS int*)(wscr + 128 + 1024 + 384);
 
     for (int rep_ = 0; rep_ < REP_P0; ++rep_) {
         ConvJob J;
@@ -733,19 +672,19 @@
         for (int m = gw; m < 1024; m += ngw) rms_row(p.in[I_MEM] + (size_t)m * 2048, MEMHAT + (size_t)m * 2048, nullptr, lane);
         for (int m = gw; m < NTOK; m += ngw) rms_row(p.in[I_X] + (size_t)m * 2048, XH + (size_t)m * 2048, X + (size_t)m * 2048, lane);
     }
-    for (int rs_ = 0; rs_ < REP_SYNC; ++rs_) grid.sync();
+    for (int rs_ = 0; rs_ < REP_SYNC; ++rs_) xcd_barrier(gbar);
 
     for (int l = 0; l < 4; ++l) {
         const bool isA = l < 2;
         for (int jb = 0; jb < 3; ++jb) {
-            pg8::Gemm g; bf16_t* O; int ldc; int c = bid;
+            pg8::Gemm g; bf16_t* O; int ldc; int c = bid; int hm = 0, ssh = 11;
             if (jb == 0) { g.A = XH; g.M = NTOK; g.K = 2048;
-                if (isA) { g.Bt = (const bf16_t*)(ws + WS_WAIN + l * SZ_WAIN); g.N = A_COLS; O = PROJ; ldc = A_COLS; }
-                else { g.Bt = (const bf16_t*)(ws + WS_WBIN + (l - 2) * SZ_WBIN); g.N = B_COLS; O = PROJ; ldc = B_COLS; } }
-            else if (jb == 1) { if (l != 0) continue; g.A = MEMHAT; g.Bt = (const bf16_t*)(ws + WS_WMEM); g.M = 1024; g.N = 4096; g.K = 2048; O = MEMKV; ldc = 4096; c = (bid + 64) % G; }
-            else { if (l != 2) continue; g.A = XH; g.Bt = (const bf16_t*)(ws + WS_WKV); g.M = NTOK; g.N = 3072; g.K = 2048; O = KVS; ldc = 3072; }
+                if (isA) { g.Bt = (const bf16_t*)(ws + WS_WAIN + l * SZ_WAIN); g.N = A_COLS; O = PROJ; ldc = A_COLS; hm = 76; }
+                else { g.Bt = (const bf16_t*)(ws + WS_WBIN + (l - 2) * SZ_WBIN); g.N = B_COLS; O = PROJ; ldc = B_COLS; hm = 18; } }
+            else if (jb == 1) { if (l != 0) continue; g.A = MEMHAT; g.Bt = (const bf16_t*)(ws + WS_WMEM); g.M = 1024; g.N = 4096; g.K = 2048; O = MEMKV; ldc = 4096; c = (bid + 64) % G; hm = 32; ssh = 8; }
+            else { if (l != 2) continue; g.A = XH; g.Bt = (const bf16_t*)(ws + WS_WKV); g.M = NTOK; g.N = 3072; g.K = 2048; O = KVS; ldc = 3072; hm = 24; }
             pg8::StaticOrder S; S.init(g.M, g.N, G, c);
-            pg8::EpiBf16<0> E{O, ldc};
+            pg8::EpiBf16<0> E{O, ldc, hm, ssh};
             for (int rep_ = 0; rep_ < REP_GEMM; ++rep_) pg8::gemm_phase(lds, g, S, E);
         }
         for (int rs_ = 0; rs_ < REP_SYNC; ++rs_) xcd_barrier(gbar);
@@ -754,24 +693,24 @@
             for (int it = gw; it < 2 * 2048; it += ngw) {
                 const int w = it >> 11, row = it & 2047; bf16_t* dst = BLK + ((size_t)w * 2048 + row) * 4096;
                 if (row < NBATCH * NCMP * 4) { const int gg = row & 3, bn = row >> 2, bb = bn / NCMP, n = bn % NCMP;
-                    const bf16_t* src = KVS + (size_t)(bb * SEQ + 16 * n) * 3072 + w * 512 + gg * HD; const float* pe = p.in[I_PE] + w * 32 * HD;
-                    for (int ll = 0; ll < 32; ++ll) { const unsigned v = *(const unsigned*)(src + (size_t)ll * 3072 + 2 * lane); const f32x2 e = *(const f32x2*)(pe + ll * HD + 2 * lane);
+                    const bf16_t* src = KVS + ((size_t)(bb * 24 + w * 4 + gg) * SEQ + 16 * n) * HD; const float* pe = p.in[I_PE] + w * 32 * HD;
+                    for (int ll = 0; ll < 32; ++ll) { const unsigned v = *(const unsigned*)(src + (size_t)ll * HD + 2 * lane); const f32x2 e = *(const f32x2*)(pe + ll * HD + 2 * lane);
                         *(unsigned*)(dst + ll * HD + 2 * lane) = pk2(bflo(v) + e.x, bfhi(v) + e.y); } }
                 else { for (int ll = 0; ll < 32; ++ll) *(unsigned*)(dst + ll * HD + 2 * lane) = 0u; }
             }
             for (int rs_ = 0; rs_ < REP_SYNC; ++rs_) xcd_barrier(gbar);
             for (int w = 0; w < 2; ++w) { pg8::Gemm g{BLK + (size_t)w * 2048 * 4096, (const bf16_t*)(ws + WS_WC1 + w * SZ_WC1), 2048, 512, 4096};
-                pg8::StaticOrder S; S.init(2048, 512, G, (bid + 128 * w) % G); pg8::EpiBf16<1> E{HID + (size_t)w * 2048 * 512, 512}; for (int rep_ = 0; rep_ < REP_GEMM; ++rep_) pg8::gemm_phase(lds, g, S, E); }
+                pg8::StaticOrder S; S.init(2048, 512, G, (bid + 128 * w) % G); pg8::EpiBf16<1> E{HID + (size_t)w * 2048 * 512, 512, 0, 11}; for (int rep_ = 0; rep_ < REP_GEMM; ++rep_) pg8::gemm_phase(lds, g, S, E); }
             for (int rs_ = 0; rs_ < REP_SYNC; ++rs_) xcd_barrier(gbar);
             for (int w = 0; w < 2; ++w) { pg8::Gemm g{HID + (size_t)w * 2048 * 512, (const bf16_t*)(ws + WS_WC2 + w * SZ_WC2), 2048, 256, 512};
-                pg8::StaticOrder S; S.init(2048, 256, G, (bid + 128 * w) % G); pg8::EpiBf16<0> E{KCV + (size_t)w * 2048 * 256, 256}; for (int rep_ = 0; rep_ < REP_GEMM; ++rep_) pg8::gemm_phase(lds, g, S, E); }
+                pg8::StaticOrder S; S.init(2048, 256, G, (bid + 128 * w) % G); pg8::EpiBf16<0> E{KCV + (size_t)w * 2048 * 256, 256, 0, 11}; for (int rep_ = 0; rep_ < REP_GEMM; ++rep_) pg8::gemm_phase(lds, g, S, E); }
             for (int rs_ = 0; rs_ < REP_SYNC; ++rs_) xcd_barrier(gbar);
         }
         if (isA) {
-            for (int rep_ = 0; rep_ < REP_ATT; ++rep_)
+            for (int rep_ = 0; rep_ < REP_ATT * REP_ATTA; ++rep_)
             for (int it = bid; it < 1792; it += G) {
                 if (it < 1536) { const int x = it & 15, bh = it >> 4; dil_attn_wg(lds, PROJ, OG, LSE, bh / 24, bh % 24, x, opq_tid()); }
-                else { const int u = it - 1536; mem_attn_wg(lds, PROJ, A_COLS, 9216, MEMKV, l, CAT, 1536, 1024, u >> 6, (u >> 4) & 3, u & 15, opq_tid()); }
+                else { const int u = it - 1536; mem_attn_wg(lds, PROJ, 76, 72, MEMKV, l, CAT, 1536, 1024, u >> 6, (u >> 4) & 3, u & 15, opq_tid()); }
             }
             for (int rs_ = 0; rs_ < REP_SYNC; ++rs_) xcd_barrier(gbar);
             for (int rep_ = 0; rep_ < REP_ATT; ++rep_)
@@ -787,14 +726,14 @@
                 const int t = tj >> 3, j = tj & 7;
                 *(u32x4*)(CAT + (size_t)t * 1536 + j * HD + 8 * c8) = w; }
         } else {
-            for (int rep_ = 0; rep_ < REP_ATT; ++rep_)
+            for (int rep_ = 0; rep_ < REP_ATT * REP_B1; ++rep_)
             for (int it = bid; it < 256; it += G) cmp_sel_wg(lds, PROJ, KCV, KCV + (size_t)2048 * 256, OCMP, SEL, it >> 6, (it >> 4) & 3, it & 15, opq_tid());
             for (int rs_ = 0; rs_ < REP_SYNC; ++rs_) xcd_barrier(gbar);
-            for (int rep_ = 0; rep_ < REP_ATT; ++rep_)
+            for (int rep_ = 0; rep_ < REP_ATT * REP_B2; ++rep_)
             for (int kq = bid; kq < 1024; kq += G) {
                 const int rnd = kq >> 8, pos = kq & 255, it = rnd * 256 + ((rnd & 1) ? (255 - pos) : pos);
                 if (it < 768) { const int qb = 15 - it / 48, bh = it % 48; nsa_attn_wg(lds, PROJ, KVS, SEL, OCMP, CAT, bh / 12, bh % 12, qb, opq_tid()); }
-                else { const int u = it - 768; mem_attn_wg(lds, PROJ, B_COLS, 1536, MEMKV, l, CAT, 2048, 1536, u >> 6, (u >> 4) & 3, u & 15, opq_tid()); }
+                else { const int u = it - 768; mem_attn_wg(lds, PROJ, 18, 12, MEMKV, l, CAT, 2048, 1536, u >> 6, (u >> 4) & 3, u & 15, opq_tid()); }
             }
         }
         for (int rs_ = 0; rs_ < REP_SYNC; ++rs_) xcd_barrier(gbar);
@@ -804,10 +743,10 @@
             { pg8::Gemm g; g.M = NTOK; g.N = 2048;
               if (hf == 0) { g.A = CAT; g.K = isA ? 1536 : 2048; g.Bt = isA ? (const bf16_t*)(ws + WS_WAOUT + l * SZ_WAOUT) : (const bf16_t*)(ws + WS_WBOUT + (l - 2) * SZ_WBOUT); }
               else { g.A = PROJ; g.K = DFF; g.Bt = (const bf16_t*)(ws + WS_WDOWN + l * SZ_WDOWN); }
-              pg8::StaticOrder S; S.init(NTOK, 2048, G, bid); pg8::EpiF32 E{OBUF, 2048}; for (int rep_ = 0; rep_ < REP_GEMM; ++rep_) pg8::gemm_phase(lds, g, S, E); }
+              pg8::StaticOrder S; S.init(NTOK, 2048, G, bid); pg8::EpiBf16<0> E{OBF, 2048, 0, 11}; for (int rep_ = 0; rep_ < REP_GEMM; ++rep_) pg8::gemm_phase(lds, g, S, E); }
             for (int rs_ = 0; rs_ < REP_SYNC; ++rs_) xcd_barrier(gbar);
             const float* gain = p.in[I_NORMG] + (l * 5 + (hf == 0 ? 1 : 3)) * 2048;
-            for (int m = gw; m < NTOK; m += ngw) rowop_row(X + (size_t)m * 2048, OBUF + (size_t)m * 2048, gain, XH + (size_t)m * 2048, opq_tid() & 63);
+            for (int m = gw; m < NTOK; m += ngw) rowop_row(X + (size_t)m * 2048, OBF + (size_t)m * 2048, gain, XH + (size_t)m * 2048, opq_tid() & 63);
             for (int rs_ = 0; rs_ < REP_SYNC; ++rs_) xcd_barrier(gbar);
         }
     }
```
